# Kernel tuning notes

Hardware: AMD Instinct MI355X
Metric: run time of the kernel (lower is better)

Reference implementation:

```python
"""Hybrid bidirectional encoder trunk (DEPTH layers), run on two request groups with shared weights.

Each layer: h = RMSNorm(x); one combined input projection of h is partitioned into three parallel
head groups: (A) a multi-scale centred pooling mixer (4 channel groups, windows 2/4/8/16),
(B) bidirectional grouped-query self-attention with per-head RMS-normalised q/k and 2-D axial rotary
positions on a GRID_W-wide token grid, swept in 128-query blocks, and (C) 4-head cross-attention into
256 memory tokens. Every group has its own SiLU gate path from the same projection. Gated group outputs
are concatenated, passed through one output projection, RMS-normalised (sandwich norm) and added to x.

Inputs:  x_prompt (BATCH, SEQ, D_MODEL), x_sample (DEC_BATCH, DEC_SEQ, D_MODEL),
         mem_prompt (BATCH, 256, D_MODEL), mem_sample (DEC_BATCH, 256, D_MODEL), per-layer stacked weights.
Outputs: (y_prompt (BATCH, SEQ, D_MODEL), y_sample (DEC_BATCH, DEC_SEQ, D_MODEL)).
"""
import jax, jax.numpy as jnp
from jax import lax
import numpy as np

D_MODEL = 1024
BATCH = 16
SEQ = 2048
DEPTH = 2
DEC_BATCH = 4
DEC_SEQ = 4096

GRID_W = 64
N_MEM = 256
HEAD_DIM = 64
N_HEADS = 8
N_KV_HEADS = 2
ATTN_W = N_HEADS * HEAD_DIM
KV_W = N_KV_HEADS * HEAD_DIM
POOL_W = 256
POOL_WINDOWS = (2, 4, 8, 16)
POOL_GROUP = POOL_W // len(POOL_WINDOWS)
N_XHEADS = 4
XATTN_W = N_XHEADS * HEAD_DIM
MIX_W = POOL_W + ATTN_W + XATTN_W
IN_W = 2 * POOL_W + 2 * ATTN_W + 2 * KV_W + 2 * XATTN_W
Q_BLOCK = 128
ROPE_THETA = 10000.0
ROPE_PAIRS = HEAD_DIM // 4
EPS = 1e-6


def rms_norm(x, g):
    xf = x.astype(jnp.float32)
    y = xf * lax.rsqrt(jnp.mean(xf * xf, axis=-1, keepdims=True) + EPS)
    return (y * g.astype(jnp.float32)).astype(x.dtype)


def axial_rope(T):
    rows = T // GRID_W
    row = jnp.repeat(jnp.arange(rows), GRID_W).astype(jnp.float32)
    col = jnp.tile(jnp.arange(GRID_W), rows).astype(jnp.float32)
    freqs = ROPE_THETA ** (-jnp.arange(ROPE_PAIRS, dtype=jnp.float32) / ROPE_PAIRS)
    ang = jnp.stack([row[:, None] * freqs, col[:, None] * freqs], axis=1)
    return jnp.cos(ang), jnp.sin(ang)


def apply_rope(x, cos, sin):
    B, T, H, D = x.shape
    xr = x.astype(jnp.float32).reshape(B, T, H, 2, 2, ROPE_PAIRS)
    a, b = xr[..., 0, :], xr[..., 1, :]
    c, s = cos[None, :, None], sin[None, :, None]
    out = jnp.stack([a * c - b * s, b * c + a * s], axis=-2)
    return out.reshape(B, T, H, D).astype(x.dtype)


def multiscale_pool(u, pool_w, pool_scale):
    B, T, _ = u.shape
    uf = u.astype(jnp.float32)
    cs = jnp.concatenate([jnp.zeros((B, 1, POOL_W), jnp.float32), jnp.cumsum(uf, axis=1)], axis=1)
    t = jnp.arange(T)
    outs = []
    for g, w in enumerate(POOL_WINDOWS):
        lo = jnp.clip(t - w // 2, 0, T)
        hi = jnp.clip(t + w - w // 2, 0, T)
        sl = slice(g * POOL_GROUP, (g + 1) * POOL_GROUP)
        csg = cs[:, :, sl]
        cnt = (hi - lo).astype(jnp.float32)[None, :, None]
        mean = (jnp.take(csg, hi, axis=1) - jnp.take(csg, lo, axis=1)) / cnt
        d = (mean - uf[:, :, sl]).astype(u.dtype)
        outs.append(jnp.einsum('btc,cd->btd', d, pool_w[g]))
    return jnp.concatenate(outs, axis=-1) * pool_scale


def block_self_attention(q, k, v):
    B, T, H, D = q.shape
    G = H // N_KV_HEADS
    nb = T // Q_BLOCK
    qb = q.reshape(B, nb, Q_BLOCK, N_KV_HEADS, G, D).transpose(1, 0, 2, 3, 4, 5)
    scale = D ** -0.5

    def one_block(qblk):
        s = jnp.einsum('bqkgd,bskd->bkgqs', qblk, k, preferred_element_type=jnp.float32) * scale
        p = jax.nn.softmax(s, axis=-1)
        return jnp.einsum('bkgqs,bskd->bqkgd', p.astype(v.dtype), v)

    o = lax.map(one_block, qb)
    return o.transpose(1, 0, 2, 3, 4, 5).reshape(B, T, H * D)


def memory_attention(q, k, v):
    B, T, XH, D = q.shape
    s = jnp.einsum('bthd,bmhd->bhtm', q, k, preferred_element_type=jnp.float32) * (D ** -0.5)
    p = jax.nn.softmax(s, axis=-1)
    return jnp.einsum('bhtm,bmhd->bthd', p.astype(v.dtype), v).reshape(B, T, XH * D)


SPLITS = [int(i) for i in np.cumsum([POOL_W, POOL_W, ATTN_W, KV_W, KV_W, ATTN_W, XATTN_W])]


def hybrid_layer(x, mem, cos, sin, norm_pre, norm_post, w_in, pool_w, pool_scale,
                 q_norm, k_norm, mem_norm, w_mem_kv, w_out):
    B, T, _ = x.shape
    h = rms_norm(x, norm_pre)
    z = jnp.einsum('btd,de->bte', h, w_in)
    u_pool, g_pool, q, k, v, g_attn, q_x, g_x = jnp.split(z, SPLITS, axis=-1)

    pool_out = multiscale_pool(u_pool, pool_w, pool_scale) * jax.nn.silu(g_pool)

    q = apply_rope(rms_norm(q.reshape(B, T, N_HEADS, HEAD_DIM), q_norm), cos, sin)
    k = apply_rope(rms_norm(k.reshape(B, T, N_KV_HEADS, HEAD_DIM), k_norm), cos, sin)
    v = v.reshape(B, T, N_KV_HEADS, HEAD_DIM)
    attn_out = block_self_attention(q, k, v) * jax.nn.silu(g_attn)

    mh = rms_norm(mem, mem_norm)
    kv_m = jnp.einsum('bmd,de->bme', mh, w_mem_kv)
    k_m, v_m = jnp.split(kv_m, [XATTN_W], axis=-1)
    M = mem.shape[1]
    x_out = memory_attention(q_x.reshape(B, T, N_XHEADS, HEAD_DIM),
                             k_m.reshape(B, M, N_XHEADS, HEAD_DIM),
                             v_m.reshape(B, M, N_XHEADS, HEAD_DIM)) * jax.nn.silu(g_x)

    mix = jnp.concatenate([pool_out, attn_out, x_out], axis=-1)
    y = jnp.einsum('bte,ed->btd', mix, w_out)
    return x + rms_norm(y, norm_post)


def run_trunk(x, mem, norm_pre, norm_post, w_in, pool_w, pool_scale,
              q_norm, k_norm, mem_norm, w_mem_kv, w_out):
    cos, sin = axial_rope(x.shape[1])
    for l in range(DEPTH):
        x = hybrid_layer(x, mem, cos, sin, norm_pre[l], norm_post[l], w_in[l], pool_w[l], pool_scale[l],
                         q_norm[l], k_norm[l], mem_norm[l], w_mem_kv[l], w_out[l])
    return x


def setup_inputs(seed: int = 0) -> dict:
    key = jax.random.key(seed)
    ks = jax.random.split(key, 16)
    f32 = jnp.float32

    def gain(k, shape):
        return 1.0 + 0.02 * jax.random.normal(k, shape, f32)

    return {
        "x_prompt": jax.random.normal(ks[0], (BATCH, SEQ, D_MODEL), f32),
        "x_sample": jax.random.normal(ks[1], (DEC_BATCH, DEC_SEQ, D_MODEL), f32),
        "mem_prompt": jax.random.normal(ks[2], (BATCH, N_MEM, D_MODEL), f32),
        "mem_sample": jax.random.normal(ks[3], (DEC_BATCH, N_MEM, D_MODEL), f32),
        "norm_pre": gain(ks[4], (DEPTH, D_MODEL)),
        "norm_post": gain(ks[5], (DEPTH, D_MODEL)),
        "w_in": jax.random.normal(ks[6], (DEPTH, D_MODEL, IN_W), f32) * D_MODEL ** -0.5,
        "pool_w": jax.random.normal(ks[7], (DEPTH, len(POOL_WINDOWS), POOL_GROUP, POOL_GROUP), f32) * POOL_GROUP ** -0.5,
        "pool_scale": 1.0 + 0.1 * jax.random.normal(ks[8], (DEPTH, POOL_W), f32),
        "q_norm": gain(ks[9], (DEPTH, HEAD_DIM)),
        "k_norm": gain(ks[10], (DEPTH, HEAD_DIM)),
        "mem_norm": gain(ks[11], (DEPTH, D_MODEL)),
        "w_mem_kv": jax.random.normal(ks[12], (DEPTH, D_MODEL, 2 * XATTN_W), f32) * D_MODEL ** -0.5,
        "w_out": jax.random.normal(ks[13], (DEPTH, MIX_W, D_MODEL), f32) * MIX_W ** -0.5,
    }


def reference(x_prompt, x_sample, mem_prompt, mem_sample, norm_pre, norm_post, w_in, pool_w, pool_scale,
              q_norm, k_norm, mem_norm, w_mem_kv, w_out):
    y_prompt = run_trunk(x_prompt, mem_prompt, norm_pre, norm_post, w_in, pool_w, pool_scale,
                         q_norm, k_norm, mem_norm, w_mem_kv, w_out)
    y_sample = run_trunk(x_sample, mem_sample, norm_pre, norm_post, w_in, pool_w, pool_scale,
                         q_norm, k_norm, mem_norm, w_mem_kv, w_out)
    return (y_prompt, y_sample)
```

## Files before the change

kernel.hip:

```cpp
#include <hip/hip_runtime.h>
#include <hip/hip_cooperative_groups.h>
#include <stdint.h>
#include <cstdio>
namespace cg = cooperative_groups;

typedef unsigned short bf16_t;
typedef short bf16x8 __attribute__((ext_vector_type(8)));
typedef float f32x4 __attribute__((ext_vector_type(4)));
typedef float f32x16 __attribute__((ext_vector_type(16)));
typedef unsigned u32x4 __attribute__((ext_vector_type(4)));
typedef unsigned u32x2 __attribute__((ext_vector_type(2)));
typedef __bf16 bf16x2_t __attribute__((ext_vector_type(2)));
typedef float f32x2_t __attribute__((ext_vector_type(2)));
#define DI __device__ __forceinline__

constexpr int NTOK = 49152;
constexpr int NPROMPT = 32768;
constexpr int DM = 1024;
constexpr int INW = 2304;
constexpr int NMEMTOK = 5120;
constexpr int DEPTH = 2;
constexpr float EPS = 1e-6f;
constexpr float L2E = 1.4426950408889634f;

constexpr size_t OFF_H    = 0;
constexpr size_t OFF_Z    = OFF_H + (size_t)NTOK * DM * 2;
constexpr size_t OFF_VT   = OFF_Z + (size_t)NTOK * INW * 2;
constexpr size_t OFF_MIX  = OFF_VT + (size_t)NTOK * 128 * 2;
constexpr size_t OFF_WIN  = OFF_MIX + (size_t)NTOK * DM * 2;
constexpr size_t OFF_WOUT = OFF_WIN + (size_t)DEPTH * INW * DM * 2;
constexpr size_t OFF_WMEM = OFF_WOUT + (size_t)DEPTH * DM * DM * 2;
constexpr size_t OFF_PW   = OFF_WMEM + (size_t)DEPTH * 512 * DM * 2;
constexpr size_t OFF_MH   = OFF_PW + (size_t)DEPTH * 4 * 64 * 64 * 2;
constexpr size_t OFF_KM   = OFF_MH + (size_t)DEPTH * NMEMTOK * DM * 2;
constexpr size_t OFF_VMT  = OFF_KM + (size_t)DEPTH * NMEMTOK * 256 * 2;
constexpr size_t OFF_ROPE = OFF_VMT + (size_t)DEPTH * NMEMTOK * 256 * 2;
constexpr size_t OFF_BAR  = OFF_ROPE + 64 * 16 * 2 * 4;
constexpr size_t BAR_BYTES = 3456 * 4;
constexpr size_t WS_TOTAL = OFF_BAR + BAR_BYTES;

struct Params {
    const float* x_prompt; const float* x_sample; const float* mem_prompt; const float* mem_sample;
    const float* norm_pre; const float* norm_post; const float* w_in; const float* pool_w; const float* pool_scale;
    const float* q_norm; const float* k_norm; const float* mem_norm; const float* w_mem_kv; const float* w_out;
    float* out; unsigned char* ws;
    int phase_begin; int phase_end;
};

DI unsigned pk_bf16(float a, float b) {
    f32x2_t v = {a, b};
    bf16x2_t r = __builtin_convertvector(v, bf16x2_t);
    return __builtin_bit_cast(unsigned, r);
}
DI int opaque_tid() { int t = threadIdx.x; asm volatile("" : "+v"(t)); return t; }
DI void lds_barrier() { asm volatile("s_waitcnt lgkmcnt(0)\n\ts_barrier" ::: "memory"); }
DI float bflo(unsigned u) { return __uint_as_float(u << 16); }
DI float bfhi(unsigned u) { return __uint_as_float(u & 0xffff0000u); }
DI float wave_sum(float v) {
    v += __shfl_xor(v, 1); v += __shfl_xor(v, 2); v += __shfl_xor(v, 4);
    v += __shfl_xor(v, 8); v += __shfl_xor(v, 16); v += __shfl_xor(v, 32);
    return v;
}
DI float xhalf_max(float v) {
    auto r = __builtin_amdgcn_permlane32_swap(__float_as_uint(v), __float_as_uint(v), false, false);
    return fmaxf(__uint_as_float(r[0]), __uint_as_float(r[1]));
}
DI float silu_f(float x) { return x * __builtin_amdgcn_rcpf(1.0f + __builtin_amdgcn_exp2f(-x * L2E)); }
DI f32x4 mfma16(bf16x8 a, bf16x8 b, f32x4 c) { return __builtin_amdgcn_mfma_f32_16x16x32_bf16(a, b, c, 0, 0, 0); }
DI f32x16 mfma32(bf16x8 a, bf16x8 b, f32x16 c) { return __builtin_amdgcn_mfma_f32_32x32x16_bf16(a, b, c, 0, 0, 0); }

DI void transpose_tile(const float* __restrict__ src, int ldn, bf16_t* __restrict__ dst, int ldk, int k0, int n0, unsigned char* smem) {
    float* tile = (float*)smem;
    const int tid = opaque_tid();
    __syncthreads();
#pragma unroll
    for (int i = 0; i < 2; ++i) {
        const int id = tid + 512 * i, r = id >> 4, c4 = id & 15;
        const f32x4 v = *(const f32x4*)(src + (size_t)(k0 + r) * ldn + n0 + c4 * 4);
        tile[r * 65 + c4 * 4 + 0] = v[0]; tile[r * 65 + c4 * 4 + 1] = v[1]; tile[r * 65 + c4 * 4 + 2] = v[2]; tile[r * 65 + c4 * 4 + 3] = v[3];
    }
    __syncthreads();
    {
        const int n = tid >> 3, kc = tid & 7;
        float v[8];
#pragma unroll
        for (int j = 0; j < 8; ++j) v[j] = tile[(kc * 8 + j) * 65 + n];
        u32x4 o; o.x = pk_bf16(v[0], v[1]); o.y = pk_bf16(v[2], v[3]); o.z = pk_bf16(v[4], v[5]); o.w = pk_bf16(v[6], v[7]);
        *(u32x4*)(dst + (size_t)(n0 + n) * ldk + k0 + kc * 8) = o;
    }
}

struct RowIn { f32x4 v[4]; };
DI RowIn rms_row_load(const float* __restrict__ src, int lane) {
    RowIn r;
#pragma unroll
    for (int j = 0; j < 4; ++j) r.v[j] = *(const f32x4*)(src + j * 256 + lane * 4);
    return r;
}
DI void rms_row_finish(const RowIn& in, const float* __restrict__ g, bf16_t* __restrict__ dst, int lane) {
    f32x4 v[4]; float ss = 0.f;
#pragma unroll
    for (int j = 0; j < 4; ++j) { v[j] = in.v[j]; ss += v[j][0] * v[j][0] + v[j][1] * v[j][1] + v[j][2] * v[j][2] + v[j][3] * v[j][3]; }
    ss = wave_sum(ss);
    const float r = rsqrtf(ss * (1.0f / 1024.0f) + EPS);
#pragma unroll
    for (int j = 0; j < 4; ++j) {
        const f32x4 gg = *(const f32x4*)(g + j * 256 + lane * 4);
        u32x2 o; o.x = pk_bf16(v[j][0] * r * gg[0], v[j][1] * r * gg[1]); o.y = pk_bf16(v[j][2] * r * gg[2], v[j][3] * r * gg[3]);
        *(u32x2*)(dst + j * 256 + lane * 4) = o;
    }
}

DI void rope_entry(int idx, float* table) {
    const int n = idx >> 4, pp = idx & 15;
    double fd = 1.0;
    for (int i = 0; i < pp; ++i) fd *= 0.5623413251903491;
    const float f = (float)fd;
    const float a = (float)n * f;
    double r = (double)a;
    const double k = rint(r * 0.15915494309189535);
    r -= k * 6.283185307179586;
    const double r2 = r * r;
    double sn = r, cs = 1.0, ts = r, tc = 1.0;
    for (int i = 1; i <= 16; ++i) {
        tc = -tc * r2 / (double)((2 * i - 1) * (2 * i));
        ts = -ts * r2 / (double)((2 * i) * (2 * i + 1));
        cs += tc; sn += ts;
    }
    table[idx * 2] = (float)cs; table[idx * 2 + 1] = (float)sn;
}

struct EpiArgs {
    bf16_t* C;
    bf16_t* VT;
    const float* qn; const float* kn; const float* rope;
};

template <int MODE>
DI void gemm_tile(const bf16_t* __restrict__ A, const bf16_t* __restrict__ Bt, int m0, int n0, const EpiArgs& e, unsigned char* smem) {
    const int tid = opaque_tid(), lane = tid & 63, wave = tid >> 6;
    const int wm = wave >> 2, wn = wave & 3;
    const int lrow = tid >> 3, lc = tid & 7;
    const unsigned char* Ab = (const unsigned char*)(A + (size_t)m0 * 1024);
    const unsigned char* Bb = (const unsigned char*)(Bt + (size_t)n0 * 1024);
    const unsigned goff = (unsigned)(lrow * 1024 + lc * 8) * 2u;
#define GA(I, KT) (*(const u32x4*)(Ab + (goff + (unsigned)((I) * 131072 + (KT) * 128))))
#define GB(I, KT) (*(const u32x4*)(Bb + (goff + (unsigned)((I) * 131072 + (KT) * 128))))
    const int st_off = lrow * 128 + ((lc ^ ((lrow >> 1) & 7)) << 4);
    const int r16 = lane & 15, q4 = lane >> 4;
    const int fr_off = r16 * 128 + ((q4 ^ (r16 >> 1)) << 4);
    const int a_base = 32768 + (wn * 64) * 128;
    const int b_base = (wm * 128) * 128;
    constexpr int TI = 8;

    f32x4 acc[4][TI];
#pragma unroll
    for (int i = 0; i < 4; ++i)
#pragma unroll
        for (int j = 0; j < TI; ++j) acc[i][j] = (f32x4){0.f, 0.f, 0.f, 0.f};

    u32x4 ra[4], rb[4];
#define G_LOAD(KT) { _Pragma("unroll") for (int i = 0; i < 4; ++i) { ra[i] = GA(i, KT); rb[i] = GB(i, KT); } }
#define G_STORE(OFF) { _Pragma("unroll") for (int i = 0; i < 4; ++i) { *(u32x4*)(smem + (OFF) + st_off + i * 8192) = ra[i]; *(u32x4*)(smem + (OFF) + 32768 + st_off + i * 8192) = rb[i]; } }
#define G_STEP(CUR, NXT, KTL, DO_ST, DO_LD) { \
        { bf16x8 wf[4], tf[TI]; \
          _Pragma("unroll") for (int i = 0; i < 4; ++i) wf[i] = *(const bf16x8*)(smem + (CUR) + a_base + i * 2048 + fr_off); \
          _Pragma("unroll") for (int i = 0; i < 4; ++i) tf[i] = *(const bf16x8*)(smem + (CUR) + b_base + i * 2048 + fr_off); \
          _Pragma("unroll") for (int ti = 0; ti < TI; ++ti) { \
              if (ti == 1) { _Pragma("unroll") for (int i = 4; i < TI; ++i) tf[i] = *(const bf16x8*)(smem + (CUR) + b_base + i * 2048 + fr_off); } \
              _Pragma("unroll") for (int fi = 0; fi < 4; ++fi) acc[fi][ti] = mfma16(wf[fi], tf[ti], acc[fi][ti]); \
              if (DO_ST) { if (ti < 4) *(u32x4*)(smem + (NXT) + st_off + ti * 8192) = ra[ti]; else *(u32x4*)(smem + (NXT) + 32768 + st_off + (ti - 4) * 8192) = rb[ti - 4]; } \
              __builtin_amdgcn_sched_barrier(0); } } \
        { bf16x8 wf[4], tf[TI]; \
          _Pragma("unroll") for (int i = 0; i < 4; ++i) wf[i] = *(const bf16x8*)(smem + (CUR) + a_base + i * 2048 + (fr_off ^ 64)); \
          _Pragma("unroll") for (int i = 0; i < 4; ++i) tf[i] = *(const bf16x8*)(smem + (CUR) + b_base + i * 2048 + (fr_off ^ 64)); \
          _Pragma("unroll") for (int ti = 0; ti < TI; ++ti) { \
              if (ti == 1) { _Pragma("unroll") for (int i = 4; i < TI; ++i) tf[i] = *(const bf16x8*)(smem + (CUR) + b_base + i * 2048 + (fr_off ^ 64)); } \
              _Pragma("unroll") for (int fi = 0; fi < 4; ++fi) acc[fi][ti] = mfma16(wf[fi], tf[ti], acc[fi][ti]); \
              if (DO_LD) { if (ti < 4) ra[ti] = GA(ti, KTL); else rb[ti - 4] = GB(ti - 4, KTL); } \
              __builtin_amdgcn_sched_barrier(0); } } }
    G_LOAD(0);
    G_STORE(0);
    G_LOAD(1);
    lds_barrier();
    for (int kt = 0; kt < 14; kt += 2) {
        G_STEP(0, 65536, kt + 2, true, true);
        lds_barrier();
        G_STEP(65536, 0, kt + 3, true, true);
        lds_barrier();
    }
    G_STEP(0, 65536, 0, true, false);
    lds_barrier();
    G_STEP(65536, 0, 0, false, false);
    lds_barrier();
#undef G_LOAD
#undef G_STORE
#undef G_STEP
#undef GA
#undef GB

    const int cb = n0 + wn * 64;
    const int tokb = m0 + wm * 128 + r16;
    if (MODE == 1) {
#pragma unroll
        for (int ti = 0; ti < TI; ++ti) {
            bf16_t* rowp = e.C + (size_t)(tokb + ti * 16) * 1024 + cb + 4 * q4;
#pragma unroll
            for (int fi = 0; fi < 4; ++fi) {
                u32x2 o; o.x = pk_bf16(acc[fi][ti][0], acc[fi][ti][1]); o.y = pk_bf16(acc[fi][ti][2], acc[fi][ti][3]);
                *(u32x2*)(rowp + fi * 16) = o;
            }
        }
    } else if (MODE == 2) {
        if (cb < 256) {
#pragma unroll
            for (int ti = 0; ti < TI; ++ti) {
                bf16_t* rowp = e.C + (size_t)(tokb + ti * 16) * 256 + cb + 4 * q4;
#pragma unroll
                for (int fi = 0; fi < 4; ++fi) {
                    u32x2 o; o.x = pk_bf16(acc[fi][ti][0], acc[fi][ti][1]); o.y = pk_bf16(acc[fi][ti][2], acc[fi][ti][3]);
                    *(u32x2*)(rowp + fi * 16) = o;
                }
            }
        } else {
            const int hx = (cb - 256) >> 6;
#pragma unroll
            for (int ti = 0; ti < TI; ++ti) {
                const int mt = tokb + ti * 16, b = mt >> 8, m = mt & 255;
                bf16_t* bp = e.VT + ((size_t)(b * 4 + hx) * 64) * 256 + m;
#pragma unroll
                for (int fi = 0; fi < 4; ++fi)
#pragma unroll
                    for (int i = 0; i < 4; ++i) bp[(size_t)(fi * 16 + 4 * q4 + i) * 256] = (bf16_t)(pk_bf16(acc[fi][ti][i], 0.f) & 0xffffu);
            }
        }
    } else {
        if (cb >= 512 && cb < 1152) {
            const bool isq = cb < 1024;
            const float* gn = isq ? e.qn : e.kn;
            const float osc = isq ? 0.125f * L2E : 1.0f;
            f32x4 g[4];
#pragma unroll
            for (int fi = 0; fi < 4; ++fi) g[fi] = *(const f32x4*)(gn + fi * 16 + 4 * q4);
#pragma unroll
            for (int ti = 0; ti < TI; ++ti) {
                const int tok = tokb + ti * 16;
                float ss = 0.f;
#pragma unroll
                for (int fi = 0; fi < 4; ++fi)
#pragma unroll
                    for (int i = 0; i < 4; ++i) ss += acc[fi][ti][i] * acc[fi][ti][i];
                ss += __shfl_xor(ss, 16); ss += __shfl_xor(ss, 32);
                const float rinv = rsqrtf(ss * (1.0f / 64.0f) + EPS);
                const int t = (tok < NPROMPT) ? (tok & 2047) : (tok & 4095);
                const int rowi = t >> 6, coli = t & 63;
                const f32x4* rt = (const f32x4*)(e.rope + (rowi * 16 + 4 * q4) * 2);
                const f32x4* ct = (const f32x4*)(e.rope + (coli * 16 + 4 * q4) * 2);
                const f32x4 r01 = rt[0], r23 = rt[1], c01 = ct[0], c23 = ct[1];
                const float rc[4] = {r01[0], r01[2], r23[0], r23[2]}, rs[4] = {r01[1], r01[3], r23[1], r23[3]};
                const float cc[4] = {c01[0], c01[2], c23[0], c23[2]}, cs[4] = {c01[1], c01[3], c23[1], c23[3]};
                float o[4][4];
#pragma unroll
                for (int i = 0; i < 4; ++i) {
                    const float a0 = acc[0][ti][i] * rinv * g[0][i], b0 = acc[1][ti][i] * rinv * g[1][i];
                    const float a1 = acc[2][ti][i] * rinv * g[2][i], b1 = acc[3][ti][i] * rinv * g[3][i];
                    o[0][i] = (a0 * rc[i] - b0 * rs[i]) * osc; o[1][i] = (b0 * rc[i] + a0 * rs[i]) * osc;
                    o[2][i] = (a1 * cc[i] - b1 * cs[i]) * osc; o[3][i] = (b1 * cc[i] + a1 * cs[i]) * osc;
                }
                bf16_t* rowp = e.C + (size_t)tok * INW + cb + 4 * q4;
#pragma unroll
                for (int fi = 0; fi < 4; ++fi) {
                    u32x2 w; w.x = pk_bf16(o[fi][0], o[fi][1]); w.y = pk_bf16(o[fi][2], o[fi][3]);
                    *(u32x2*)(rowp + fi * 16) = w;
                }
            }
        } else if (cb >= 1152 && cb < 1280) {
            const int kvh = (cb - 1152) >> 6;
#pragma unroll
            for (int ti = 0; ti < TI; ++ti) {
                const int tok = tokb + ti * 16;
                bf16_t* bp; size_t T;
                if (tok < NPROMPT) { const int b = tok >> 11, t = tok & 2047; T = 2048; bp = e.VT + ((size_t)(b * 2 + kvh) * 64) * 2048 + t; }
                else { const int b = (tok - NPROMPT) >> 12, t = tok & 4095; T = 4096; bp = e.VT + (size_t)NPROMPT * 128 + ((size_t)(b * 2 + kvh) * 64) * 4096 + t; }
#pragma unroll
                for (int fi = 0; fi < 4; ++fi)
#pragma unroll
                    for (int i = 0; i < 4; ++i) bp[(size_t)(fi * 16 + 4 * q4 + i) * T] = (bf16_t)(pk_bf16(acc[fi][ti][i], 0.f) & 0xffffu);
            }
        } else {
            const int kind = (cb < 256) ? 0 : ((cb >= 1792 && cb < 2048) ? 2 : 1);
#pragma unroll
            for (int ti = 0; ti < TI; ++ti) {
                bf16_t* rowp = e.C + (size_t)(tokb + ti * 16) * INW + cb + 4 * q4;
#pragma unroll
                for (int fi = 0; fi < 4; ++fi) {
                    float v[4];
#pragma unroll
                    for (int i = 0; i < 4; ++i) { const float x = acc[fi][ti][i]; v[i] = (kind == 0) ? x : ((kind == 2) ? x * (0.125f * L2E) : silu_f(x)); }
                    u32x2 o; o.x = pk_bf16(v[0], v[1]); o.y = pk_bf16(v[2], v[3]);
                    *(u32x2*)(rowp + fi * 16) = o;
                }
            }
        }
    }
}

#define SB_() __builtin_amdgcn_sched_barrier(0)
#define KFRAG(KS, KB) (*(const bf16x8*)(kp + (KB) * 4096 + k_off + ((((KS) * 2 + h) ^ kswz) << 4)))
#define VFRAG(KK, DB) (*(const bf16x8*)(vp + (DB) * 4096 + v_off + ((((KK) * 2 + h) ^ vswz) << 4)))
#define EXP4(S, I0) { _Pragma("unroll") for (int i_ = (I0); i_ < (I0) + 4; ++i_) { S[i_] = __builtin_amdgcn_exp2f(S[i_] - mb); rs += S[i_]; } }
#define EXP4F(S, I0) { f32x2_t a_ = {S[(I0)], S[(I0) + 1]}, b_ = {S[(I0) + 2], S[(I0) + 3]}; \
        a_ = a_ - (f32x2_t){mb, mb}; b_ = b_ - (f32x2_t){mb, mb}; \
        S[(I0)] = __builtin_amdgcn_exp2f(a_.x); S[(I0) + 1] = __builtin_amdgcn_exp2f(a_.y); S[(I0) + 2] = __builtin_amdgcn_exp2f(b_.x); S[(I0) + 3] = __builtin_amdgcn_exp2f(b_.y); \
        rs2 += (f32x2_t){S[(I0)], S[(I0) + 1]} + (f32x2_t){S[(I0) + 2], S[(I0) + 3]}; }
#define EXPQ(S, I0) { if (FIXM) EXP4F(S, I0) else EXP4(S, I0) }
#define PACK8(S, I0) ({ u32x4 t_; t_.x = pk_bf16(S[(I0)], S[(I0) + 1]); t_.y = pk_bf16(S[(I0) + 2], S[(I0) + 3]); t_.z = pk_bf16(S[(I0) + 4], S[(I0) + 5]); t_.w = pk_bf16(S[(I0) + 6], S[(I0) + 7]); __builtin_bit_cast(bf16x8, t_); })
DI float max8(const f32x16& s, int i0, float mx) {
    mx = fmaxf(fmaxf(mx, s[i0]), s[i0 + 1]); mx = fmaxf(fmaxf(mx, s[i0 + 2]), s[i0 + 3]);
    mx = fmaxf(fmaxf(mx, s[i0 + 4]), s[i0 + 5]); mx = fmaxf(fmaxf(mx, s[i0 + 6]), s[i0 + 7]);
    return mx;
}
#define EXP2F(S, I0) { S[(I0)] = __builtin_amdgcn_exp2f(S[(I0)]); S[(I0) + 1] = __builtin_amdgcn_exp2f(S[(I0) + 1]); rs += S[(I0)] + S[(I0) + 1]; \
        asm volatile("" : "+v"(S[(I0)]), "+v"(S[(I0) + 1]), "+v"(rs)); }
#define PIN1(X) asm volatile("" : "+v"(X))
template <bool DO_PV, bool DO_QK>
DI void attn_step_fix(f32x16& s0, f32x16& s1, f32x16& n0, f32x16& n1, const bf16x8 (&pp)[4], bf16x8 (&pc)[4],
                      f32x16& o0, f32x16& o1, const float m, float& lsum, const bf16x8 (&qf)[4],
                      const unsigned char* kp, const unsigned char* vp, int k_off, int kswz, int v_off, int vswz, int h) {
    bf16x8 va0, vb0, va1, vb1, va2, vb2, va3, vb3, ka0, kb0, ka1, kb1, ka2, kb2, ka3, kb3;
    float rs = 0.f;
    if (DO_PV) { va0 = VFRAG(0, 0); vb0 = VFRAG(0, 1); va1 = VFRAG(1, 0); vb1 = VFRAG(1, 1); }
    EXP2F(s0, 0);  if (DO_PV) { o0 = mfma32(va0, pp[0], o0); va2 = VFRAG(2, 0); vb2 = VFRAG(2, 1); } SB_();
    EXP2F(s0, 2);  if (DO_PV) { o1 = mfma32(vb0, pp[0], o1); va3 = VFRAG(3, 0); vb3 = VFRAG(3, 1); } SB_();
    EXP2F(s0, 4);  if (DO_PV) { o0 = mfma32(va1, pp[1], o0); } if (DO_QK) { ka0 = KFRAG(0, 0); kb0 = KFRAG(0, 1); } SB_();
    EXP2F(s0, 6);  if (DO_PV) { o1 = mfma32(vb1, pp[1], o1); } if (DO_QK) { ka1 = KFRAG(1, 0); kb1 = KFRAG(1, 1); } SB_();
    EXP2F(s0, 8);  if (DO_PV) { o0 = mfma32(va2, pp[2], o0); } SB_();
    EXP2F(s0, 10); if (DO_PV) { o1 = mfma32(vb2, pp[2], o1); } pc[0] = PACK8(s0, 0); PIN1(pc[0]); SB_();
    EXP2F(s0, 12); if (DO_PV) { o0 = mfma32(va3, pp[3], o0); } SB_();
    EXP2F(s0, 14); if (DO_PV) { o1 = mfma32(vb3, pp[3], o1); } SB_();
    EXP2F(s1, 0);  if (DO_QK) { n0 = mfma32(ka0, qf[0], (f32x16){0.f, 0.f, 0.f, 0.f, 0.f, 0.f, 0.f, 0.f, 0.f, 0.f, 0.f, 0.f, 0.f, 0.f, 0.f, 0.f}); ka2 = KFRAG(2, 0); kb2 = KFRAG(2, 1); } pc[1] = PACK8(s0, 8); PIN1(pc[1]); SB_();
    EXP2F(s1, 2);  if (DO_QK) { n1 = mfma32(kb0, qf[0], (f32x16){0.f, 0.f, 0.f, 0.f, 0.f, 0.f, 0.f, 0.f, 0.f, 0.f, 0.f, 0.f, 0.f, 0.f, 0.f, 0.f}); ka3 = KFRAG(3, 0); kb3 = KFRAG(3, 1); } SB_();
    EXP2F(s1, 4);  if (DO_QK) { n0 = mfma32(ka1, qf[1], n0); } SB_();
    EXP2F(s1, 6);  if (DO_QK) { n1 = mfma32(kb1, qf[1], n1); } SB_();
    EXP2F(s1, 8);  if (DO_QK) { n0 = mfma32(ka2, qf[2], n0); } pc[2] = PACK8(s1, 0); PIN1(pc[2]); SB_();
    EXP2F(s1, 10); if (DO_QK) { n1 = mfma32(kb2, qf[2], n1); } SB_();
    EXP2F(s1, 12); if (DO_QK) { n0 = mfma32(ka3, qf[3], n0); } SB_();
    EXP2F(s1, 14); if (DO_QK) { n1 = mfma32(kb3, qf[3], n1); } pc[3] = PACK8(s1, 8); PIN1(pc[3]);
    lsum += rs;
    SB_();
}
template <bool DO_PV, bool DO_QK, bool FIXM>
DI void attn_step(f32x16& s0, f32x16& s1, f32x16& n0, f32x16& n1, const bf16x8 (&pp)[4], bf16x8 (&pc)[4],
                  f32x16& o0, f32x16& o1, float& m, float& lsum, const bf16x8 (&qf)[4],
                  const unsigned char* kp, const unsigned char* vp, int k_off, int kswz, int v_off, int vswz, int h) {
    if (FIXM) { attn_step_fix<DO_PV, DO_QK>(s0, s1, n0, n1, pp, pc, o0, o1, m, lsum, qf, kp, vp, k_off, kswz, v_off, vswz, h); return; }
    bf16x8 va0, vb0, va1, vb1, va2, vb2, va3, vb3, ka0, kb0, ka1, kb1, ka2, kb2, ka3, kb3;
    if (DO_PV) { va0 = VFRAG(0, 0); vb0 = VFRAG(0, 1); va1 = VFRAG(1, 0); vb1 = VFRAG(1, 1); }
    float mx = s0[0];
    if (DO_PV) o0 = mfma32(va0, pp[0], o0);
    if (!FIXM) mx = max8(s0, 0, mx);
    SB_();
    if (DO_PV) { o1 = mfma32(vb0, pp[0], o1); va2 = VFRAG(2, 0); vb2 = VFRAG(2, 1); }
    if (!FIXM) mx = max8(s0, 8, mx);
    SB_();
    if (DO_PV) { o0 = mfma32(va1, pp[1], o0); va3 = VFRAG(3, 0); vb3 = VFRAG(3, 1); }
    if (!FIXM) mx = max8(s1, 0, mx);
    SB_();
    if (DO_PV) o1 = mfma32(vb1, pp[1], o1);
    bool need = false; float alpha = 1.0f;
    if (!FIXM) {
        mx = max8(s1, 8, mx);
        mx = xhalf_max(mx);
        need = mx > m + 8.0f;
        const float mnew = need ? mx : m;
        alpha = __builtin_amdgcn_exp2f(m - mnew);
        m = mnew;
    }
    const float mb = m;
    float rs = 0.f; f32x2_t rs2 = {0.f, 0.f};
    SB_();
    if (DO_PV) o0 = mfma32(va2, pp[2], o0);
    if (DO_QK) { ka0 = KFRAG(0, 0); kb0 = KFRAG(0, 1); }
    EXPQ(s0, 0);
    SB_();
    if (DO_PV) o1 = mfma32(vb2, pp[2], o1);
    if (DO_QK) { ka1 = KFRAG(1, 0); kb1 = KFRAG(1, 1); }
    EXPQ(s0, 4);
    SB_();
    if (DO_PV) o0 = mfma32(va3, pp[3], o0);
    EXPQ(s0, 8);
    SB_();
    if (DO_PV) o1 = mfma32(vb3, pp[3], o1);
    EXPQ(s0, 12);
    SB_();
    if (DO_QK) { n0 = mfma32(ka0, qf[0], (f32x16){0.f, 0.f, 0.f, 0.f, 0.f, 0.f, 0.f, 0.f, 0.f, 0.f, 0.f, 0.f, 0.f, 0.f, 0.f, 0.f}); ka2 = KFRAG(2, 0); kb2 = KFRAG(2, 1); }
    EXPQ(s1, 0);
    SB_();
    if (DO_QK) { n1 = mfma32(kb0, qf[0], (f32x16){0.f, 0.f, 0.f, 0.f, 0.f, 0.f, 0.f, 0.f, 0.f, 0.f, 0.f, 0.f, 0.f, 0.f, 0.f, 0.f}); ka3 = KFRAG(3, 0); kb3 = KFRAG(3, 1); }
    EXPQ(s1, 4);
    SB_();
    if (DO_QK) n0 = mfma32(ka1, qf[1], n0);
    EXPQ(s1, 8);
    SB_();
    if (DO_QK) n1 = mfma32(kb1, qf[1], n1);
    EXPQ(s1, 12);
    SB_();
    if (DO_QK) n0 = mfma32(ka2, qf[2], n0);
    pc[0] = PACK8(s0, 0);
    SB_();
    if (DO_QK) n1 = mfma32(kb2, qf[2], n1);
    pc[1] = PACK8(s0, 8);
    SB_();
    if (DO_QK) n0 = mfma32(ka3, qf[3], n0);
    pc[2] = PACK8(s1, 0);
    SB_();
    if (DO_QK) n1 = mfma32(kb3, qf[3], n1);
    pc[3] = PACK8(s1, 8);
    if (FIXM) lsum += rs2.x + rs2.y; else lsum = lsum * alpha + rs;
    SB_();
    if (!FIXM) {
        if (__builtin_amdgcn_ballot_w64(need)) {
#pragma unroll
            for (int i = 0; i < 16; ++i) { o0[i] *= alpha; o1[i] *= alpha; }
        }
    }
}

template <bool FIXM>
DI void attn_item(const bf16_t* __restrict__ Q, int ldq, const bf16_t* __restrict__ K, int ldk, const bf16_t* __restrict__ VT, int ldv,
                  int nkeys, bf16_t* __restrict__ O, const bf16_t* __restrict__ G, unsigned char* smem, float mfix) {
    const int tid = opaque_tid(), lane = tid & 63, wave = tid >> 6;
    const int r = lane & 31, h = lane >> 5;
    bf16x8 qf[4];
    {
        const bf16_t* qp = Q + (size_t)(wave * 32 + r) * ldq + h * 8;
#pragma unroll
        for (int ks = 0; ks < 4; ++ks) qf[ks] = *(const bf16x8*)(qp + ks * 16);
    }
    const int lrow = tid >> 3, lc = tid & 7;
    const bf16_t* Kg = K + (size_t)lrow * ldk + lc * 8;
    const bf16_t* Vg = VT + (size_t)lrow * ldv + lc * 8;
    const int st_off = lrow * 128 + ((lc ^ ((lrow >> 1) & 7)) << 4);
    const int pr = (r & ~12) | ((r & 4) << 1) | ((r & 8) >> 1);
    const int kswz = (pr >> 1) & 7, vswz = (r >> 1) & 7;
    const int k_off = pr * 128, v_off = r * 128;
    const int nt = nkeys >> 6;

    f32x16 o0, o1, sa0, sa1, sb0, sb1;
#pragma unroll
    for (int i = 0; i < 16; ++i) { o0[i] = 0.f; o1[i] = 0.f; }
    float m = FIXM ? mfix : -1e30f, lsum = 0.f;
    bf16x8 pa[4], pb[4];

    u32x4 rk, rv;
#define A_LOAD(U) { const int kt_ = ((U) + 2 < nt) ? (U) + 2 : nt - 1; rk = *(const u32x4*)(Kg + (size_t)(kt_ * 64) * ldk); rv = *(const u32x4*)(Vg + (U) * 64); }
#define A_STORE(OFF) { *(u32x4*)(smem + (OFF) + st_off) = rk; *(u32x4*)(smem + (OFF) + 8192 + st_off) = rv; }
    rk = *(const u32x4*)(Kg); rv = *(const u32x4*)(Kg + (size_t)64 * ldk);
    __syncthreads();
    A_STORE(16384);
    A_LOAD(0);
    A_STORE(0);
    A_LOAD(1);
    lds_barrier();
    {
        const unsigned char* kp = smem + 16384;
        sa0 = mfma32(KFRAG(0, 0), qf[0], (f32x16){0.f, 0.f, 0.f, 0.f, 0.f, 0.f, 0.f, 0.f, 0.f, 0.f, 0.f, 0.f, 0.f, 0.f, 0.f, 0.f});
        sa1 = mfma32(KFRAG(0, 1), qf[0], (f32x16){0.f, 0.f, 0.f, 0.f, 0.f, 0.f, 0.f, 0.f, 0.f, 0.f, 0.f, 0.f, 0.f, 0.f, 0.f, 0.f});
#pragma unroll
        for (int ks = 1; ks < 4; ++ks) { sa0 = mfma32(KFRAG(ks, 0), qf[ks], sa0); sa1 = mfma32(KFRAG(ks, 1), qf[ks], sa1); }
    }
    attn_step<false, true, FIXM>(sa0, sa1, sb0, sb1, pb, pa, o0, o1, m, lsum, qf, smem + 16384 + 8192, smem, k_off, kswz, v_off, vswz, h);
    lds_barrier();
    for (int t = 1; t < nt - 1; t += 2) {
        A_STORE(16384);
        A_LOAD(t + 1);
        SB_();
        attn_step<true, true, FIXM>(sb0, sb1, sa0, sa1, pa, pb, o0, o1, m, lsum, qf, smem, smem + 8192, k_off, kswz, v_off, vswz, h);
        lds_barrier();
        A_STORE(0);
        A_LOAD(t + 2);
        SB_();
        attn_step<true, true, FIXM>(sa0, sa1, sb0, sb1, pb, pa, o0, o1, m, lsum, qf, smem + 16384, smem + 16384 + 8192, k_off, kswz, v_off, vswz, h);
        lds_barrier();
    }
    A_STORE(16384);
    const bf16_t* gp = G + (size_t)(wave * 32 + r) * INW + 4 * h;
    u32x2 gga[4], ggb[4];
#pragma unroll
    for (int gq = 0; gq < 4; ++gq) { gga[gq] = *(const u32x2*)(gp + 8 * gq); ggb[gq] = *(const u32x2*)(gp + 32 + 8 * gq); }
    SB_();
    attn_step<true, false, FIXM>(sb0, sb1, sa0, sa1, pa, pb, o0, o1, m, lsum, qf, smem, smem + 8192, k_off, kswz, v_off, vswz, h);
    lds_barrier();
    {
        const unsigned char* vp = smem + 16384 + 8192;
#pragma unroll
        for (int kk = 0; kk < 4; ++kk) { o0 = mfma32(VFRAG(kk, 0), pb[kk], o0); o1 = mfma32(VFRAG(kk, 1), pb[kk], o1); }
    }
#undef A_LOAD
#undef A_STORE
    const float lt = lsum + __shfl_xor(lsum, 32);
    const float inv = 1.0f / lt;
    bf16_t* op = O + (size_t)(wave * 32 + r) * 1024 + 4 * h;
#pragma unroll
    for (int gq = 0; gq < 4; ++gq) {
        {
            const u32x2 gg = gga[gq];
            u32x2 w;
            w.x = pk_bf16(o0[4 * gq] * inv * bflo(gg.x), o0[4 * gq + 1] * inv * bfhi(gg.x));
            w.y = pk_bf16(o0[4 * gq + 2] * inv * bflo(gg.y), o0[4 * gq + 3] * inv * bfhi(gg.y));
            *(u32x2*)(op + 8 * gq) = w;
        }
        {
            const u32x2 gg = ggb[gq];
            u32x2 w;
            w.x = pk_bf16(o1[4 * gq] * inv * bflo(gg.x), o1[4 * gq + 1] * inv * bfhi(gg.x));
            w.y = pk_bf16(o1[4 * gq + 2] * inv * bflo(gg.y), o1[4 * gq + 3] * inv * bfhi(gg.y));
            *(u32x2*)(op + 32 + 8 * gq) = w;
        }
    }
}

DI void cross_item(const bf16_t* __restrict__ Q, const bf16_t* __restrict__ K, const bf16_t* __restrict__ VT,
                   bf16_t* __restrict__ O, const bf16_t* __restrict__ G, unsigned char* smem) {
    const int tid = opaque_tid(), lane = tid & 63, wave = tid >> 6;
    const int r = lane & 31, h = lane >> 5;
    bf16x8 qf[4];
    {
        const bf16_t* qp = Q + (size_t)(wave * 32 + r) * INW + h * 8;
#pragma unroll
        for (int ks = 0; ks < 4; ++ks) qf[ks] = *(const bf16x8*)(qp + ks * 16);
    }
    const int lrow = tid >> 3, lc = tid & 7;
    const int st_off = lrow * 128 + ((lc ^ ((lrow >> 1) & 7)) << 4);
    {
        u32x4 kk[4], vv[4];
#pragma unroll
        for (int i = 0; i < 4; ++i) { kk[i] = *(const u32x4*)(K + (size_t)(lrow + 64 * i) * 256 + lc * 8); vv[i] = *(const u32x4*)(VT + (size_t)lrow * 256 + (i * 8 + lc) * 8); }
        __syncthreads();
#pragma unroll
        for (int i = 0; i < 4; ++i) { *(u32x4*)(smem + i * 16384 + st_off) = kk[i]; *(u32x4*)(smem + i * 16384 + 8192 + st_off) = vv[i]; }
    }
    const bf16_t* gp = G + (size_t)(wave * 32 + r) * INW + 4 * h;
    u32x2 gga[4], ggb[4];
#pragma unroll
    for (int gq = 0; gq < 4; ++gq) { gga[gq] = *(const u32x2*)(gp + 8 * gq); ggb[gq] = *(const u32x2*)(gp + 32 + 8 * gq); }
    __syncthreads();
    const int pr = (r & ~12) | ((r & 4) << 1) | ((r & 8) >> 1);
    const int kswz = (pr >> 1) & 7, vswz = (r >> 1) & 7;
    const int k_off = pr * 128, v_off = r * 128;
    f32x16 o0, o1;
#pragma unroll
    for (int i = 0; i < 16; ++i) { o0[i] = 0.f; o1[i] = 0.f; }
    float m = -1e30f, lsum = 0.f;
#pragma unroll 1
    for (int kt = 0; kt < 4; ++kt) {
        const unsigned char* kp = smem + kt * 16384;
        const unsigned char* vp = kp + 8192;
        f32x16 s0, s1;
        s0 = mfma32(KFRAG(0, 0), qf[0], (f32x16){0.f, 0.f, 0.f, 0.f, 0.f, 0.f, 0.f, 0.f, 0.f, 0.f, 0.f, 0.f, 0.f, 0.f, 0.f, 0.f});
        s1 = mfma32(KFRAG(0, 1), qf[0], (f32x16){0.f, 0.f, 0.f, 0.f, 0.f, 0.f, 0.f, 0.f, 0.f, 0.f, 0.f, 0.f, 0.f, 0.f, 0.f, 0.f});
#pragma unroll
        for (int ks = 1; ks < 4; ++ks) { s0 = mfma32(KFRAG(ks, 0), qf[ks], s0); s1 = mfma32(KFRAG(ks, 1), qf[ks], s1); }
        float mx = s0[0];
        mx = max8(s0, 0, mx); mx = max8(s0, 8, mx); mx = max8(s1, 0, mx); mx = max8(s1, 8, mx);
        mx = xhalf_max(mx);
        const float mnew = fmaxf(m, mx);
        const float alpha = __builtin_amdgcn_exp2f(m - mnew);
        m = mnew;
        const float mb = mnew;
        float rs = 0.f;
#pragma unroll
        for (int i = 0; i < 16; ++i) { s0[i] = __builtin_amdgcn_exp2f(s0[i] - mb); s1[i] = __builtin_amdgcn_exp2f(s1[i] - mb); rs += s0[i] + s1[i]; }
        lsum = lsum * alpha + rs;
#pragma unroll
        for (int i = 0; i < 16; ++i) { o0[i] *= alpha; o1[i] *= alpha; }
        bf16x8 pf[4];
        pf[0] = PACK8(s0, 0); pf[1] = PACK8(s0, 8); pf[2] = PACK8(s1, 0); pf[3] = PACK8(s1, 8);
#pragma unroll
        for (int kk2 = 0; kk2 < 4; ++kk2) { o0 = mfma32(VFRAG(kk2, 0), pf[kk2], o0); o1 = mfma32(VFRAG(kk2, 1), pf[kk2], o1); }
    }
    const float lt = lsum + __shfl_xor(lsum, 32);
    const float inv = 1.0f / lt;
    bf16_t* op = O + (size_t)(wave * 32 + r) * 1024 + 4 * h;
#pragma unroll
    for (int gq = 0; gq < 4; ++gq) {
        {
            const u32x2 gg = gga[gq];
            u32x2 w;
            w.x = pk_bf16(o0[4 * gq] * inv * bflo(gg.x), o0[4 * gq + 1] * inv * bfhi(gg.x));
            w.y = pk_bf16(o0[4 * gq + 2] * inv * bflo(gg.y), o0[4 * gq + 3] * inv * bfhi(gg.y));
            *(u32x2*)(op + 8 * gq) = w;
        }
        {
            const u32x2 gg = ggb[gq];
            u32x2 w;
            w.x = pk_bf16(o1[4 * gq] * inv * bflo(gg.x), o1[4 * gq + 1] * inv * bfhi(gg.x));
            w.y = pk_bf16(o1[4 * gq + 2] * inv * bflo(gg.y), o1[4 * gq + 3] * inv * bfhi(gg.y));
            *(u32x2*)(op + 32 + 8 * gq) = w;
        }
    }
}

DI void pool_item(const bf16_t* __restrict__ Z, const bf16_t* __restrict__ PWT, const float* __restrict__ pscale, bf16_t* __restrict__ MIX,
                  int tokg0, unsigned char* smem) {
    const int tid = opaque_tid(), lane = tid & 63, wave = tid >> 6;
    const int T = (tokg0 < NPROMPT) ? 2048 : 4096;
    const int t0 = tokg0 & (T - 1);
    constexpr int RS = 528;
    const int g = wave & 3, half = 1 << g;
    const int r16 = lane & 15, q4 = lane >> 4;
    const bf16_t* pw = PWT + (size_t)g * 4096 + r16 * 64 + q4 * 8;
    bf16x8 wfr[4][2]; f32x4 psr[4]; u32x2 ggr[2][4];
#pragma unroll
    for (int fi = 0; fi < 4; ++fi) {
        psr[fi] = *(const f32x4*)(pscale + g * 64 + fi * 16 + 4 * q4);
#pragma unroll
        for (int ks = 0; ks < 2; ++ks) wfr[fi][ks] = *(const bf16x8*)(pw + fi * 16 * 64 + ks * 32);
#pragma unroll
        for (int t2 = 0; t2 < 2; ++t2) ggr[t2][fi] = *(const u32x2*)(Z + ((size_t)tokg0 + ((wave >> 2) * 2 + t2) * 16 + r16) * INW + 256 + g * 64 + fi * 16 + 4 * q4);
    }
    __syncthreads();
    for (int id = tid; id < 80 * 32; id += 512) {
        const int rr = id >> 5, c = id & 31;
        const int t = t0 - 8 + rr;
        u32x4 v = (u32x4){0u, 0u, 0u, 0u};
        if (t >= 0 && t < T) v = *(const u32x4*)(Z + (size_t)(tokg0 - 8 + rr) * INW + c * 8);
        *(u32x4*)(smem + rr * RS + c * 16) = v;
    }
    __syncthreads();
    {
        const int th = wave >> 2;
        bf16x8 df[2][2];
#pragma unroll
        for (int t2 = 0; t2 < 2; ++t2)
#pragma unroll
            for (int ks = 0; ks < 2; ++ks) {
                const int tl = (th * 2 + t2) * 16 + r16, t = t0 + tl;
                const int lo = max(t - half, 0), hi = min(t + half, T);
                const float icnt = 1.0f / (float)(hi - lo);
                float s[8];
#pragma unroll
                for (int j = 0; j < 8; ++j) s[j] = 0.f;
                const unsigned char* bp = smem + (tl + 8 - half) * RS + (g * 64 + ks * 32 + q4 * 8) * 2;
                for (int j = 0; j < 2 * half; ++j) {
                    const u32x4 v = *(const u32x4*)(bp + j * RS);
                    s[0] += bflo(v.x); s[1] += bfhi(v.x); s[2] += bflo(v.y); s[3] += bfhi(v.y);
                    s[4] += bflo(v.z); s[5] += bfhi(v.z); s[6] += bflo(v.w); s[7] += bfhi(v.w);
                }
                const u32x4 c = *(const u32x4*)(bp + half * RS);
                u32x4 o;
                o.x = pk_bf16(s[0] * icnt - bflo(c.x), s[1] * icnt - bfhi(c.x));
                o.y = pk_bf16(s[2] * icnt - bflo(c.y), s[3] * icnt - bfhi(c.y));
                o.z = pk_bf16(s[4] * icnt - bflo(c.z), s[5] * icnt - bfhi(c.z));
                o.w = pk_bf16(s[6] * icnt - bflo(c.w), s[7] * icnt - bfhi(c.w));
                df[t2][ks] = __builtin_bit_cast(bf16x8, o);
            }
        f32x4 acc[4][2];
#pragma unroll
        for (int i = 0; i < 4; ++i)
#pragma unroll
            for (int j = 0; j < 2; ++j) acc[i][j] = (f32x4){0.f, 0.f, 0.f, 0.f};
#pragma unroll
        for (int fi = 0; fi < 4; ++fi)
#pragma unroll
            for (int ks = 0; ks < 2; ++ks) {
                const bf16x8 wf = wfr[fi][ks];
#pragma unroll
                for (int t2 = 0; t2 < 2; ++t2) acc[fi][t2] = mfma16(wf, df[t2][ks], acc[fi][t2]);
            }
#pragma unroll
        for (int t2 = 0; t2 < 2; ++t2) {
            const size_t tok = (size_t)tokg0 + (th * 2 + t2) * 16 + r16;
#pragma unroll
            for (int fi = 0; fi < 4; ++fi) {
                const int n = g * 64 + fi * 16 + 4 * q4;
                const f32x4 ps = psr[fi];
                const u32x2 gg = ggr[t2][fi];
                u32x2 w;
                w.x = pk_bf16(acc[fi][t2][0] * ps[0] * bflo(gg.x), acc[fi][t2][1] * ps[1] * bfhi(gg.x));
                w.y = pk_bf16(acc[fi][t2][2] * ps[2] * bflo(gg.y), acc[fi][t2][3] * ps[3] * bfhi(gg.y));
                *(u32x2*)(MIX + tok * 1024 + n) = w;
            }
        }
    }
}

struct PostIn { u32x4 yv[2]; f32x4 xv[4]; };
DI PostIn post_row_load(const float* __restrict__ xsrc, const bf16_t* __restrict__ yh, int lane) {
    PostIn r;
#pragma unroll
    for (int j = 0; j < 2; ++j) r.yv[j] = *(const u32x4*)(yh + j * 512 + lane * 8);
#pragma unroll
    for (int j = 0; j < 2; ++j) { r.xv[2 * j] = *(const f32x4*)(xsrc + j * 512 + lane * 8); r.xv[2 * j + 1] = *(const f32x4*)(xsrc + j * 512 + lane * 8 + 4); }
    return r;
}
DI void post_row_finish(const PostIn& in, bf16_t* __restrict__ yh, const float* __restrict__ gpost, const float* __restrict__ gpre_next,
                        float* __restrict__ xdst, bool last, int lane) {
    u32x4 yv[2]; f32x4 xv[4];
#pragma unroll
    for (int j = 0; j < 2; ++j) yv[j] = in.yv[j];
#pragma unroll
    for (int j = 0; j < 4; ++j) xv[j] = in.xv[j];
    float y[16];
#pragma unroll
    for (int j = 0; j < 2; ++j) {
        y[8 * j + 0] = bflo(yv[j].x); y[8 * j + 1] = bfhi(yv[j].x); y[8 * j + 2] = bflo(yv[j].y); y[8 * j + 3] = bfhi(yv[j].y);
        y[8 * j + 4] = bflo(yv[j].z); y[8 * j + 5] = bfhi(yv[j].z); y[8 * j + 6] = bflo(yv[j].w); y[8 * j + 7] = bfhi(yv[j].w);
    }
    float ss = 0.f;
#pragma unroll
    for (int i = 0; i < 16; ++i) ss += y[i] * y[i];
    ss = wave_sum(ss);
    const float r = rsqrtf(ss * (1.0f / 1024.0f) + EPS);
    float xn[16]; float ss2 = 0.f;
#pragma unroll
    for (int j = 0; j < 2; ++j) {
        const f32x4 g0 = *(const f32x4*)(gpost + j * 512 + lane * 8), g1 = *(const f32x4*)(gpost + j * 512 + lane * 8 + 4);
#pragma unroll
        for (int i = 0; i < 4; ++i) {
            xn[8 * j + i] = xv[2 * j][i] + y[8 * j + i] * r * g0[i];
            xn[8 * j + 4 + i] = xv[2 * j + 1][i] + y[8 * j + 4 + i] * r * g1[i];
        }
    }
#pragma unroll
    for (int i = 0; i < 16; ++i) ss2 += xn[i] * xn[i];
#pragma unroll
    for (int j = 0; j < 2; ++j) {
        *(f32x4*)(xdst + j * 512 + lane * 8) = (f32x4){xn[8 * j], xn[8 * j + 1], xn[8 * j + 2], xn[8 * j + 3]};
        *(f32x4*)(xdst + j * 512 + lane * 8 + 4) = (f32x4){xn[8 * j + 4], xn[8 * j + 5], xn[8 * j + 6], xn[8 * j + 7]};
    }
    if (!last) {
        ss2 = wave_sum(ss2);
        const float r2 = rsqrtf(ss2 * (1.0f / 1024.0f) + EPS);
#pragma unroll
        for (int j = 0; j < 2; ++j) {
            const f32x4 g0 = *(const f32x4*)(gpre_next + j * 512 + lane * 8), g1 = *(const f32x4*)(gpre_next + j * 512 + lane * 8 + 4);
            u32x4 o;
            o.x = pk_bf16(xn[8 * j] * r2 * g0[0], xn[8 * j + 1] * r2 * g0[1]);
            o.y = pk_bf16(xn[8 * j + 2] * r2 * g0[2], xn[8 * j + 3] * r2 * g0[3]);
            o.z = pk_bf16(xn[8 * j + 4] * r2 * g1[0], xn[8 * j + 5] * r2 * g1[1]);
            o.w = pk_bf16(xn[8 * j + 6] * r2 * g1[2], xn[8 * j + 7] * r2 * g1[3]);
            *(u32x4*)(yh + j * 512 + lane * 8) = o;
        }
    }
}

#define XB_TMO      128
#define XB_XCNT(j)  (256  + 64 * (j))
#define XB_XSUB(j)  (1280 + 64 * (j))
#define XB_XGEN(j)  (2304 + 64 * (j))
#define XB_TOP      3328
#define XB_TOPGEN   3392
#define XCD_BAR_WORDS 3456
#define XB_SPIN_CAP (1u << 18)
#define LAS __attribute__((address_space(3)))
DI unsigned xb_ld(unsigned* p)              { return __hip_atomic_load(p, __ATOMIC_RELAXED, __HIP_MEMORY_SCOPE_AGENT); }
DI unsigned xb_add(unsigned* p, unsigned v) { return __hip_atomic_fetch_add(p, v, __ATOMIC_RELAXED, __HIP_MEMORY_SCOPE_AGENT); }
DI unsigned xb_xcc_id() { return (unsigned)__builtin_amdgcn_s_getreg((3 << 11) | 20) & 0xFu; }
#define XB_SPIN(cond, bar) do { unsigned _sp = 0; while (cond) { __builtin_amdgcn_s_sleep(1); \
    if ((++_sp & 255u) == 0u) { if (xb_ld(&(bar)[XB_TMO])) break; if (_sp > XB_SPIN_CAP) { atomicAdd(&(bar)[XB_TMO], 1u); break; } } } } while (0)
struct XcdBarrier { unsigned* bar; unsigned x; volatile LAS unsigned* st; };
DI XcdBarrier xcd_barrier_post(unsigned* bar, volatile LAS unsigned* st) {
    XcdBarrier b; b.bar = bar; b.x = xb_xcc_id(); b.st = st;
    if (threadIdx.x == 0) (void)xb_add(&bar[XB_XCNT(b.x)], 1u);
    return b;
}
DI void xcd_barrier_complete(unsigned* bar, unsigned x, unsigned& nloc, unsigned& nx) {
    const unsigned G = gridDim.x * gridDim.y * gridDim.z;
    unsigned sum, cnt, mine, sp = 0u;
    for (;;) {
        sum = 0u; cnt = 0u; mine = 0u;
#pragma unroll
        for (unsigned j = 0; j < 16; ++j) { const unsigned c = xb_ld(&bar[XB_XCNT(j)]); sum += c; cnt += (c > 0u) ? 1u : 0u; mine = (j == x) ? c : mine; }
        if (sum == G) break;
        __builtin_amdgcn_s_sleep(1);
        if ((++sp & 255u) == 0u) { if (xb_ld(&bar[XB_TMO])) break; if (sp > XB_SPIN_CAP) { atomicAdd(&bar[XB_TMO], 1u); break; } }
    }
    nloc = mine > 0u ? mine : 1u; nx = cnt > 0u ? cnt : 1u;
}
DI void xcd_barrier(const XcdBarrier& b) {
    asm volatile("s_waitcnt vmcnt(0)" ::: "memory");
    __syncthreads();
    if (threadIdx.x == 0) {
        unsigned* bar = b.bar;
        __builtin_amdgcn_s_waitcnt(0);
        unsigned nloc = b.st[0], nx = b.st[1];
        if (nloc == 0u) { xcd_barrier_complete(bar, b.x, nloc, nx); b.st[0] = nloc; b.st[1] = nx; }
        const unsigned old = xb_add(&bar[XB_XSUB(b.x)], 1u);
        const unsigned gen = old / nloc;
        if (old + 1u == (gen + 1u) * nloc) {
            __builtin_amdgcn_fence(__ATOMIC_RELEASE, "agent");
            asm volatile("s_waitcnt vmcnt(0)" ::: "memory");
            const unsigned og = xb_add(&bar[XB_TOP], 1u);
            const unsigned tg = og / nx;
            if (og + 1u == (tg + 1u) * nx) xb_add(&bar[XB_TOPGEN], 1u);
            else XB_SPIN(xb_ld(&bar[XB_TOPGEN]) == tg, bar);
            __builtin_amdgcn_fence(__ATOMIC_ACQUIRE, "agent");
            xb_add(&bar[XB_XGEN(b.x)], 1u);
            asm volatile("s_waitcnt vmcnt(0)" ::: "memory");
        } else {
            XB_SPIN(xb_ld(&bar[XB_XGEN(b.x)]) == gen, bar);
            __builtin_amdgcn_fence(__ATOMIC_ACQUIRE, "agent");
            asm volatile("s_waitcnt vmcnt(0)" ::: "memory");
        }
    }
    __syncthreads();
}

__global__ void __launch_bounds__(512, 2) fwd_megakernel(Params p) {
    __shared__ __attribute__((aligned(16))) unsigned char smem[131072];
    __shared__ uint4 xb_words;
    cg::grid_group grid = cg::this_grid();
    const int nb = gridDim.x, bid = blockIdx.x;
    if (threadIdx.x == 0) xb_words = make_uint4(0u, 0u, 0u, 0u);
    __syncthreads();
    XcdBarrier xb = xcd_barrier_post((unsigned*)(p.ws + OFF_BAR), (volatile LAS unsigned*)&xb_words);
    if (p.phase_end > 1000) grid.sync();
    for (int ph = p.phase_begin; ph < p.phase_end; ++ph) {
        const int tid = opaque_tid(), lane = tid & 63, wave = tid >> 6;
        unsigned char* ws = p.ws;
        bf16_t* H = (bf16_t*)(ws + OFF_H);
        bf16_t* Z = (bf16_t*)(ws + OFF_Z);
        bf16_t* VT = (bf16_t*)(ws + OFF_VT);
        bf16_t* MIX = (bf16_t*)(ws + OFF_MIX);
        bf16_t* WIN = (bf16_t*)(ws + OFF_WIN);
        bf16_t* WOUT = (bf16_t*)(ws + OFF_WOUT);
        bf16_t* WMEM = (bf16_t*)(ws + OFF_WMEM);
        bf16_t* PW = (bf16_t*)(ws + OFF_PW);
        bf16_t* MH = (bf16_t*)(ws + OFF_MH);
        bf16_t* KM = (bf16_t*)(ws + OFF_KM);
        bf16_t* VMT = (bf16_t*)(ws + OFF_VMT);
        float* ROPE = (float*)(ws + OFF_ROPE);
        if (ph == 0) {
            for (int i = bid; i < 1928; i += nb) {
                if (i < 1152) { const int l = i / 576, j = i % 576, kt = j / 36, ntile = j % 36;
                    transpose_tile(p.w_in + (size_t)l * DM * INW, INW, WIN + (size_t)l * INW * DM, DM, kt * 64, ntile * 64, smem);
                } else if (i < 1664) { const int ii = i - 1152, l = ii / 256, j = ii % 256, kt = j / 16, ntile = j % 16;
                    transpose_tile(p.w_out + (size_t)l * DM * DM, DM, WOUT + (size_t)l * DM * DM, DM, kt * 64, ntile * 64, smem);
                } else if (i < 1920) { const int ii = i - 1664, l = ii / 128, j = ii % 128, kt = j / 8, ntile = j % 8;
                    transpose_tile(p.w_mem_kv + (size_t)l * DM * 512, 512, WMEM + (size_t)l * 512 * DM, DM, kt * 64, ntile * 64, smem);
                } else { const int ii = i - 1920;
                    transpose_tile(p.pool_w + (size_t)ii * 4096, 64, PW + (size_t)ii * 4096, 64, 0, 0, smem);
                }
            }
            {
                constexpr int NR = NTOK + 2 * NMEMTOK;
                auto desc = [&](int i, const float*& src, const float*& g, bf16_t*& dst) {
                    if (i < NTOK) { src = (i < NPROMPT) ? p.x_prompt + (size_t)i * DM : p.x_sample + (size_t)(i - NPROMPT) * DM; g = p.norm_pre; dst = H + (size_t)i * DM; }
                    else { const int ii = i - NTOK, l = ii / NMEMTOK, mt = ii % NMEMTOK;
                           src = (mt < 4096) ? p.mem_prompt + (size_t)mt * DM : p.mem_sample + (size_t)(mt - 4096) * DM; g = p.mem_norm + l * DM; dst = MH + ((size_t)l * NMEMTOK + mt) * DM; }
                };
                int i = bid * 8 + wave;
                if (i < NR) {
                    const float *s, *g; bf16_t* d; desc(i, s, g, d);
                    RowIn cur = rms_row_load(s, lane);
                    for (; i < NR; i += nb * 8) {
                        const int in = (i + nb * 8 < NR) ? i + nb * 8 : NR - 1;
                        const float *s2, *g2; bf16_t* d2; desc(in, s2, g2, d2);
                        const RowIn nxt = rms_row_load(s2, lane);
                        rms_row_finish(cur, g, d, lane);
                        cur = nxt; g = g2; d = d2;
                    }
                }
            }
            for (int i = bid * 512 + tid; i < 1024; i += nb * 512) rope_entry(i, ROPE);
        } else {
            const int l = (ph - 1) >> 2, sub = (ph - 1) & 3;
            if (sub == 0) {
                EpiArgs e; e.C = Z; e.VT = VT; e.qn = p.q_norm + l * 64; e.kn = p.k_norm + l * 64; e.rope = ROPE;
                const bf16_t* Wl = WIN + (size_t)l * INW * DM;
                EpiArgs e2; e2.C = KM + (size_t)l * NMEMTOK * 256; e2.VT = VMT + (size_t)l * NMEMTOK * 256; e2.qn = nullptr; e2.kn = nullptr; e2.rope = nullptr;
                const bf16_t* Wm = WMEM + (size_t)l * 512 * DM;
                const bf16_t* Am = MH + (size_t)l * NMEMTOK * DM;
                for (int i = bid; i < 1728 + 40; i += nb) {
                    if (i < 1728) {
                        const int j = i >> 3, mg = j / 72, rem = j % 72;
                        const int mt = (i & 7) * 24 + mg * 8 + (rem & 7), ntile = rem >> 3;
                        gemm_tile<0>(H, Wl, mt * 256, ntile * 256, e, smem);
                    } else {
                        const int j = i - 1728;
                        gemm_tile<2>(Am, Wm, (j >> 1) * 256, (j & 1) * 256, e2, smem);
                    }
                }
            } else if (sub == 1) {
                float gq = fabsf(p.q_norm[l * 64 + lane]), gk = fabsf(p.k_norm[l * 64 + lane]);
#pragma unroll
                for (int o = 1; o < 64; o <<= 1) { gq = fmaxf(gq, __shfl_xor(gq, o)); gk = fmaxf(gk, __shfl_xor(gk, o)); }
                const float mfix = 8.0f * gq * gk * 1.02f * L2E;
                const bool fixm = mfix < 28.0f;
                for (int i = bid; i < 3072; i += nb) {
                    if (i < 1536) {
                        int b, kvh, j, T; size_t tok0, vtb;
                        if (i < 512) { const int R = i >> 8, ip = i & 255, grp = ip & 7; j = R * 32 + (ip >> 3); b = grp >> 1; kvh = grp & 1; T = 4096;
                            tok0 = (size_t)NPROMPT + (size_t)b * 4096; vtb = (size_t)NPROMPT * 128 + ((size_t)(b * 2 + kvh) * 64) * 4096; }
                        else { const int ii = i - 512, R = ii >> 8, ip = ii & 255, grp = R * 8 + (ip & 7); j = ip >> 3; b = grp >> 1; kvh = grp & 1; T = 2048;
                            tok0 = (size_t)b * 2048; vtb = ((size_t)(b * 2 + kvh) * 64) * 2048; }
                        const int qblk = j >> 2, head = kvh * 4 + (j & 3);
                        const size_t q0 = tok0 + (size_t)qblk * 256;
                        if (fixm) attn_item<true>(Z + q0 * INW + 512 + head * 64, INW, Z + tok0 * INW + 1024 + kvh * 64, INW, VT + vtb, T, T,
                                  MIX + q0 * 1024 + 256 + head * 64, Z + q0 * INW + 1280 + head * 64, smem, mfix);
                        else attn_item<false>(Z + q0 * INW + 512 + head * 64, INW, Z + tok0 * INW + 1024 + kvh * 64, INW, VT + vtb, T, T,
                                  MIX + q0 * 1024 + 256 + head * 64, Z + q0 * INW + 1280 + head * 64, smem, 0.f);
                    } else if (i < 2304) {
                        const int ii = i - 1536, qb = ii >> 2, hx = ii & 3;
                        const size_t q0 = (size_t)qb * 256;
                        const int b = (q0 < NPROMPT) ? (int)(q0 >> 11) : 16 + (int)((q0 - NPROMPT) >> 12);
cross_item(Z + q0 * INW + 1792 + hx * 64, KM + ((size_t)l * NMEMTOK + (size_t)b * 256) * 256 + hx * 64,
                                   VMT + (size_t)l * NMEMTOK * 256 + ((size_t)(b * 4 + hx) * 64) * 256,
                                   MIX + q0 * 1024 + 768 + hx * 64, Z + q0 * INW + 2048 + hx * 64, smem);
                    } else {
                        pool_item(Z, PW + (size_t)l * 4 * 4096, p.pool_scale + l * 256, MIX, (i - 2304) * 64, smem);
                    }
                }
            } else if (sub == 2) {
                EpiArgs e; e.C = H; e.VT = nullptr; e.qn = nullptr; e.kn = nullptr; e.rope = nullptr;
                const bf16_t* Wl = WOUT + (size_t)l * DM * DM;
                for (int i = bid; i < 768; i += nb) {
                    const int j = i >> 3, mg = j >> 5, rem = j & 31;
                    const int mt = (i & 7) * 24 + mg * 8 + (rem & 7), ntile = rem >> 3;
                    gemm_tile<1>(MIX, Wl, mt * 256, ntile * 256, e, smem);
                }
            } else {
                const bool last = (l == DEPTH - 1);
                auto xsrc = [&](int i) -> const float* {
                    return (l == 0) ? ((i < NPROMPT) ? p.x_prompt + (size_t)i * DM : p.x_sample + (size_t)(i - NPROMPT) * DM) : p.out + (size_t)i * DM; };
                int i = bid * 8 + wave;
                if (i < NTOK) {
                    PostIn cur = post_row_load(xsrc(i), H + (size_t)i * DM, lane);
                    for (; i < NTOK; i += nb * 8) {
                        const int in = (i + nb * 8 < NTOK) ? i + nb * 8 : i;
                        const PostIn nxt = post_row_load(xsrc(in), H + (size_t)in * DM, lane);
                        post_row_finish(cur, H + (size_t)i * DM, p.norm_post + l * DM, p.norm_pre + (last ? l : l + 1) * DM, p.out + (size_t)i * DM, last, lane);
                        cur = nxt;
                    }
                }
            }
        }
        if (ph + 1 < p.phase_end) xcd_barrier(xb);
    }
}

extern "C" void kernel_launch(void* const* d_in, const int* in_sizes, int n_in, void* d_out, int out_size, void* d_ws, size_t ws_size,
                              hipStream_t stream) {
    static int grid_blocks = 0;
    if (!grid_blocks) {
        int dev = 0, cus = 0, per_cu = 0;
        hipGetDevice(&dev);
        hipDeviceGetAttribute(&cus, hipDeviceAttributeMultiprocessorCount, dev);
        hipOccupancyMaxActiveBlocksPerMultiprocessor(&per_cu, fwd_megakernel, 512, 0);
        if (per_cu > 1) per_cu = 1;
        if (per_cu < 1) per_cu = 1;
        grid_blocks = cus * per_cu;
    }
    Params p{};
    p.x_prompt = (const float*)d_in[0]; p.x_sample = (const float*)d_in[1]; p.mem_prompt = (const float*)d_in[2]; p.mem_sample = (const float*)d_in[3];
    p.norm_pre = (const float*)d_in[4]; p.norm_post = (const float*)d_in[5]; p.w_in = (const float*)d_in[6]; p.pool_w = (const float*)d_in[7];
    p.pool_scale = (const float*)d_in[8]; p.q_norm = (const float*)d_in[9]; p.k_norm = (const float*)d_in[10]; p.mem_norm = (const float*)d_in[11];
    p.w_mem_kv = (const float*)d_in[12]; p.w_out = (const float*)d_in[13];
    p.out = (float*)d_out; p.ws = (unsigned char*)d_ws;
    p.phase_begin = 0; p.phase_end = 1 + 4 * DEPTH;
    if (ws_size < WS_TOTAL) { fprintf(stderr, "workspace too small: %zu < %zu\n", ws_size, (size_t)WS_TOTAL); return; }
    hipMemsetAsync((unsigned char*)d_ws + OFF_BAR, 0, BAR_BYTES, stream);
    void* args[] = {&p};
    hipError_t e = hipLaunchCooperativeKernel((void*)fwd_megakernel, dim3(grid_blocks), dim3(512), args, 0, stream);
    if (e != hipSuccess) fprintf(stderr, "cooperative launch failed: %s (grid %d)\n", hipGetErrorString(e), grid_blocks);
}
```

Before: 1.779 ms.

## Rewrite GEMM tile main loop with direct global-to-LDS loads and 8-wave ping-pong

Replaces the register-staged double-buffered GEMM mainloop with global_load_lds async copies into a 4-slot swizzled LDS layout. The tile is split into 2x2 quadrants, with explicit ds_read_b128, waitcnt, barriers and setprio interleaved around the MFMA blocks. The intent is to free VGPRs and overlap the global fetch with the matrix math. Because the per-wave output mapping changes, the epilogues are reworked, and the q/k RMS sum-of-squares is now combined across waves through LDS. Wave reductions also switch from shfl_xor to DPP and permlane swaps, and tid/lane variables are scoped more tightly.

```diff
diff --git a/kernel.hip b/kernel.hip
--- a/kernel.hip
+++ b/kernel.hip
@@ -56,9 +56,19 @@
 DI void lds_barrier() { asm volatile("s_waitcnt lgkmcnt(0)\n\ts_barrier" ::: "memory"); }
 DI float bflo(unsigned u) { return __uint_as_float(u << 16); }
 DI float bfhi(unsigned u) { return __uint_as_float(u & 0xffff0000u); }
+template <int CTRL> DI float dppf(float v) { return __uint_as_float(__builtin_amdgcn_update_dpp(0u, __float_as_uint(v), CTRL, 0xf, 0xf, true)); }
+DI float x16_add(float v) { auto r = __builtin_amdgcn_permlane16_swap(__float_as_uint(v), __float_as_uint(v), false, false); return __uint_as_float(r[0]) + __uint_as_float(r[1]); }
+DI float x32_add(float v) { auto r = __builtin_amdgcn_permlane32_swap(__float_as_uint(v), __float_as_uint(v), false, false); return __uint_as_float(r[0]) + __uint_as_float(r[1]); }
+DI float x16_max(float v) { auto r = __builtin_amdgcn_permlane16_swap(__float_as_uint(v), __float_as_uint(v), false, false); return fmaxf(__uint_as_float(r[0]), __uint_as_float(r[1])); }
+DI float x32_max(float v) { auto r = __builtin_amdgcn_permlane32_swap(__float_as_uint(v), __float_as_uint(v), false, false); return fmaxf(__uint_as_float(r[0]), __uint_as_float(r[1])); }
 DI float wave_sum(float v) {
-    v += __shfl_xor(v, 1); v += __shfl_xor(v, 2); v += __shfl_xor(v, 4);
-    v += __shfl_xor(v, 8); v += __shfl_xor(v, 16); v += __shfl_xor(v, 32);
+    v += dppf<0xB1>(v); v += dppf<0x4E>(v); v += dppf<0x141>(v); v += dppf<0x140>(v);
+    v = x16_add(v); v = x32_add(v);
+    return v;
+}
+DI float wave_max(float v) {
+    v = fmaxf(v, dppf<0xB1>(v)); v = fmaxf(v, dppf<0x4E>(v)); v = fmaxf(v, dppf<0x141>(v)); v = fmaxf(v, dppf<0x140>(v));
+    v = x16_max(v); v = x32_max(v);
     return v;
 }
 DI float xhalf_max(float v) {
@@ -136,170 +146,238 @@
     const float* qn; const float* kn; const float* rope;
 };
 
+DI int g8_lds_byte(int r, int c) { const int st = (r >> 4) * 2 + (c >> 5), rr = r & 15, cc = c & 31, ob = rr * 64 + cc * 2; return st * 1024 + (ob ^ (((ob >> 9) & 1) << 5)); }
+DI void g8_stage_rc(int b, int& R, int& C) { const int st = b >> 10, sb = b & 1023, swz = sb ^ (((sb >> 9) & 1) << 5); R = (st >> 1) * 16 + (swz >> 6); C = (st & 1) * 32 + ((swz & 63) >> 1); }
+
 template <int MODE>
 DI void gemm_tile(const bf16_t* __restrict__ A, const bf16_t* __restrict__ Bt, int m0, int n0, const EpiArgs& e, unsigned char* smem) {
+    constexpr int K = 1024, BK = 64, HALF = 128, HTB = 16384, nt = K / BK;
     const int tid = opaque_tid(), lane = tid & 63, wave = tid >> 6;
-    const int wm = wave >> 2, wn = wave & 3;
-    const int lrow = tid >> 3, lc = tid & 7;
-    const unsigned char* Ab = (const unsigned char*)(A + (size_t)m0 * 1024);
-    const unsigned char* Bb = (const unsigned char*)(Bt + (size_t)n0 * 1024);
-    const unsigned goff = (unsigned)(lrow * 1024 + lc * 8) * 2u;
-#define GA(I, KT) (*(const u32x4*)(Ab + (goff + (unsigned)((I) * 131072 + (KT) * 128))))
-#define GB(I, KT) (*(const u32x4*)(Bb + (goff + (unsigned)((I) * 131072 + (KT) * 128))))
-    const int st_off = lrow * 128 + ((lc ^ ((lrow >> 1) & 7)) << 4);
-    const int r16 = lane & 15, q4 = lane >> 4;
-    const int fr_off = r16 * 128 + ((q4 ^ (r16 >> 1)) << 4);
-    const int a_base = 32768 + (wn * 64) * 128;
-    const int b_base = (wm * 128) * 128;
-    constexpr int TI = 8;
-
-    f32x4 acc[4][TI];
-#pragma unroll
-    for (int i = 0; i < 4; ++i)
-#pragma unroll
-        for (int j = 0; j < TI; ++j) acc[i][j] = (f32x4){0.f, 0.f, 0.f, 0.f};
-
-    u32x4 ra[4], rb[4];
-#define G_LOAD(KT) { _Pragma("unroll") for (int i = 0; i < 4; ++i) { ra[i] = GA(i, KT); rb[i] = GB(i, KT); } }
-#define G_STORE(OFF) { _Pragma("unroll") for (int i = 0; i < 4; ++i) { *(u32x4*)(smem + (OFF) + st_off + i * 8192) = ra[i]; *(u32x4*)(smem + (OFF) + 32768 + st_off + i * 8192) = rb[i]; } }
-#define G_STEP(CUR, NXT, KTL, DO_ST, DO_LD) { \
-        { bf16x8 wf[4], tf[TI]; \
-          _Pragma("unroll") for (int i = 0; i < 4; ++i) wf[i] = *(const bf16x8*)(smem + (CUR) + a_base + i * 2048 + fr_off); \
-          _Pragma("unroll") for (int i = 0; i < 4; ++i) tf[i] = *(const bf16x8*)(smem + (CUR) + b_base + i * 2048 + fr_off); \
-          _Pragma("unroll") for (int ti = 0; ti < TI; ++ti) { \
-              if (ti == 1) { _Pragma("unroll") for (int i = 4; i < TI; ++i) tf[i] = *(const bf16x8*)(smem + (CUR) + b_base + i * 2048 + fr_off); } \
-              _Pragma("unroll") for (int fi = 0; fi < 4; ++fi) acc[fi][ti] = mfma16(wf[fi], tf[ti], acc[fi][ti]); \
-              if (DO_ST) { if (ti < 4) *(u32x4*)(smem + (NXT) + st_off + ti * 8192) = ra[ti]; else *(u32x4*)(smem + (NXT) + 32768 + st_off + (ti - 4) * 8192) = rb[ti - 4]; } \
-              __builtin_amdgcn_sched_barrier(0); } } \
-        { bf16x8 wf[4], tf[TI]; \
-          _Pragma("unroll") for (int i = 0; i < 4; ++i) wf[i] = *(const bf16x8*)(smem + (CUR) + a_base + i * 2048 + (fr_off ^ 64)); \
-          _Pragma("unroll") for (int i = 0; i < 4; ++i) tf[i] = *(const bf16x8*)(smem + (CUR) + b_base + i * 2048 + (fr_off ^ 64)); \
-          _Pragma("unroll") for (int ti = 0; ti < TI; ++ti) { \
-              if (ti == 1) { _Pragma("unroll") for (int i = 4; i < TI; ++i) tf[i] = *(const bf16x8*)(smem + (CUR) + b_base + i * 2048 + (fr_off ^ 64)); } \
-              _Pragma("unroll") for (int fi = 0; fi < 4; ++fi) acc[fi][ti] = mfma16(wf[fi], tf[ti], acc[fi][ti]); \
-              if (DO_LD) { if (ti < 4) ra[ti] = GA(ti, KTL); else rb[ti - 4] = GB(ti - 4, KTL); } \
-              __builtin_amdgcn_sched_barrier(0); } } }
-    G_LOAD(0);
-    G_STORE(0);
-    G_LOAD(1);
-    lds_barrier();
-    for (int kt = 0; kt < 14; kt += 2) {
-        G_STEP(0, 65536, kt + 2, true, true);
-        lds_barrier();
-        G_STEP(65536, 0, kt + 3, true, true);
-        lds_barrier();
-    }
-    G_STEP(0, 65536, 0, true, false);
-    lds_barrier();
-    G_STEP(65536, 0, 0, false, false);
-    lds_barrier();
-#undef G_LOAD
-#undef G_STORE
-#undef G_STEP
-#undef GA
-#undef GB
-
-    const int cb = n0 + wn * 64;
-    const int tokb = m0 + wm * 128 + r16;
+    const int wr = wave >> 2, wc = wave & 3, fr = lane & 15, fq = lane >> 4;
+    int sR0, sC0, sR1, sC1;
+    g8_stage_rc(tid * 16, sR0, sC0); g8_stage_rc(tid * 16 + 8192, sR1, sC1);
+    const unsigned so0b = (unsigned)(sR0 * K + sC0) * 2u, so1b = (unsigned)(sR1 * K + sC1) * 2u;
+    __attribute__((address_space(3))) unsigned char* lds = (__attribute__((address_space(3))) unsigned char*)smem;
+#define G8_SA(b, h) (((b) * 2 + (h)) * HTB)
+#define G8_SB(b, h) ((4 + (b) * 2 + (h)) * HTB)
+#define G8_STAGE(POFF, BASE, br, kt) { const unsigned char* g_ = (const unsigned char*)((BASE) + (size_t)(br) * K + (kt) * BK); \
+        __builtin_amdgcn_global_load_lds((const __attribute__((address_space(1))) unsigned*)(g_ + so0b), (__attribute__((address_space(3))) unsigned*)(lds + (POFF) + tid * 16), 16, 0, 0); \
+        __builtin_amdgcn_global_load_lds((const __attribute__((address_space(1))) unsigned*)(g_ + so1b), (__attribute__((address_space(3))) unsigned*)(lds + (POFF) + tid * 16 + 8192), 16, 0, 0); }
+    const int lane_off = (fr * 64 + fq * 16) ^ ((fr >> 3) << 5);
+    const unsigned ldsA = (unsigned)(size_t)lds + (unsigned)(lane_off + wr * 8192);
+    const unsigned ldsB = (unsigned)(size_t)lds + (unsigned)(lane_off + wc * 4096);
+#define G8_DSR(dst, addr, OFF) asm volatile("ds_read_b128 %0, %1 offset:" #OFF : "=v"(dst) : "v"(addr))
+#define G8_LDA(dst, b, h) { const unsigned a_ = ldsA + G8_SA(b, h); \
+        G8_DSR(dst[0][0], a_, 0); G8_DSR(dst[0][1], a_, 1024); G8_DSR(dst[1][0], a_, 2048); G8_DSR(dst[1][1], a_, 3072); \
+        G8_DSR(dst[2][0], a_, 4096); G8_DSR(dst[2][1], a_, 5120); G8_DSR(dst[3][0], a_, 6144); G8_DSR(dst[3][1], a_, 7168); }
+#define G8_LDB(dst, b, h) { const unsigned a_ = ldsB + G8_SB(b, h); \
+        G8_DSR(dst[0][0], a_, 0); G8_DSR(dst[0][1], a_, 1024); G8_DSR(dst[1][0], a_, 2048); G8_DSR(dst[1][1], a_, 3072); }
+#define G8_TIE_A(AT) asm volatile("s_waitcnt lgkmcnt(0)" : "+v"(AT[0][0]), "+v"(AT[0][1]), "+v"(AT[1][0]), "+v"(AT[1][1]), "+v"(AT[2][0]), "+v"(AT[2][1]), "+v"(AT[3][0]), "+v"(AT[3][1]) :: "memory")
+#define G8_TIE_B(BX) asm volatile("s_waitcnt lgkmcnt(0)" : "+v"(BX[0][0]), "+v"(BX[0][1]), "+v"(BX[1][0]), "+v"(BX[1][1]) :: "memory")
+#define G8_MMA(ai, bj, AT, BX) { __builtin_amdgcn_s_setprio(1); \
+        _Pragma("unroll") for (int m = 0; m < 4; ++m) _Pragma("unroll") for (int n = 0; n < 2; ++n) _Pragma("unroll") for (int k = 0; k < 2; ++k) \
+            acc[ai][bj][m][n] = mfma16(BX[n][k], AT[m][k], acc[ai][bj][m][n]); \
+        __builtin_amdgcn_s_setprio(0); }
+#define G8_WV(n) asm volatile("s_waitcnt vmcnt(" #n ")" ::: "memory")
+#define G8_WL(n) asm volatile("s_waitcnt lgkmcnt(" #n ")" ::: "memory")
+#define G8_BAR __builtin_amdgcn_s_barrier()
+#define G8_SCHED __builtin_amdgcn_sched_barrier(0)
+    f32x4 acc[2][2][4][2];
+#pragma unroll
+    for (int a = 0; a < 2; ++a)
+#pragma unroll
+        for (int b = 0; b < 2; ++b)
+#pragma unroll
+            for (int m = 0; m < 4; ++m)
+#pragma unroll
+                for (int n = 0; n < 2; ++n) acc[a][b][m][n] = (f32x4){0.f, 0.f, 0.f, 0.f};
+    bf16x8 At[4][2], B0[2][2], B1[2][2];
+    __syncthreads();
+    G8_STAGE(G8_SB(0, 0), Bt, n0, 0); G8_STAGE(G8_SA(0, 0), A, m0, 0);
+    G8_STAGE(G8_SB(0, 1), Bt, n0 + HALF, 0); G8_STAGE(G8_SA(0, 1), A, m0 + HALF, 0);
+    if (wr == 1) G8_BAR;
+    G8_WV(4); G8_BAR;
+    G8_STAGE(G8_SB(1, 0), Bt, n0, 1); G8_STAGE(G8_SA(1, 0), A, m0, 1); G8_STAGE(G8_SB(1, 1), Bt, n0 + HALF, 1);
+    G8_WV(6); G8_BAR;
+    for (int t = 0; t < nt - 2; t += 2) {
+        G8_LDB(B0, 0, 0); G8_SCHED; G8_LDA(At, 0, 0); G8_STAGE(G8_SA(1, 1), A, m0 + HALF, t + 1);
+        G8_WL(8); G8_BAR; G8_TIE_B(B0); G8_TIE_A(At); G8_MMA(0, 0, At, B0); G8_BAR; G8_SCHED;
+        G8_LDB(B1, 0, 1); G8_STAGE(G8_SB(0, 0), Bt, n0, t + 2);
+        G8_BAR; G8_TIE_B(B1); G8_MMA(0, 1, At, B1); G8_BAR;
+        G8_LDA(At, 0, 1); G8_STAGE(G8_SA(0, 0), A, m0, t + 2);
+        G8_BAR; G8_TIE_A(At); G8_MMA(1, 0, At, B0); G8_BAR; G8_SCHED;
+        G8_STAGE(G8_SB(0, 1), Bt, n0 + HALF, t + 2);
+        G8_WV(6); G8_BAR; G8_MMA(1, 1, At, B1); G8_BAR;
+        G8_LDB(B0, 1, 0); G8_SCHED; G8_LDA(At, 1, 0); G8_STAGE(G8_SA(0, 1), A, m0 + HALF, t + 2);
+        G8_WL(8); G8_BAR; G8_TIE_B(B0); G8_TIE_A(At); G8_MMA(0, 0, At, B0); G8_BAR; G8_SCHED;
+        G8_LDB(B1, 1, 1); G8_STAGE(G8_SB(1, 0), Bt, n0, t + 3);
+        G8_BAR; G8_TIE_B(B1); G8_MMA(0, 1, At, B1); G8_BAR;
+        G8_LDA(At, 1, 1); G8_STAGE(G8_SA(1, 0), A, m0, t + 3);
+        G8_BAR; G8_TIE_A(At); G8_MMA(1, 0, At, B0); G8_BAR; G8_SCHED;
+        G8_STAGE(G8_SB(1, 1), Bt, n0 + HALF, t + 3);
+        G8_WV(6); G8_BAR; G8_MMA(1, 1, At, B1); G8_BAR;
+    }
+    {
+        G8_LDB(B0, 0, 0); G8_LDA(At, 0, 0); G8_STAGE(G8_SA(1, 1), A, m0 + HALF, nt - 1);
+        G8_BAR; G8_TIE_B(B0); G8_TIE_A(At); G8_MMA(0, 0, At, B0); G8_BAR;
+        G8_LDB(B1, 0, 1); G8_BAR; G8_TIE_B(B1); G8_MMA(0, 1, At, B1); G8_BAR;
+        G8_LDA(At, 0, 1); G8_WV(4); G8_BAR; G8_TIE_A(At); G8_MMA(1, 0, At, B0); G8_MMA(1, 1, At, B1); G8_BAR;
+    }
+    {
+        G8_LDB(B0, 1, 0); G8_LDA(At, 1, 0); G8_WV(2); G8_BAR; G8_TIE_B(B0); G8_TIE_A(At); G8_MMA(0, 0, At, B0); G8_BAR;
+        G8_LDB(B1, 1, 1); G8_WV(0); G8_BAR; G8_TIE_B(B1); G8_MMA(0, 1, At, B1); G8_BAR;
+        G8_LDA(At, 1, 1); G8_BAR; G8_TIE_A(At); G8_MMA(1, 0, At, B0); G8_MMA(1, 1, At, B1); G8_BAR;
+    }
+    if (wr == 0) G8_BAR;
+#undef G8_SA
+#undef G8_SB
+#undef G8_STAGE
+#undef G8_LDA
+#undef G8_LDB
+#undef G8_DSR
+#undef G8_TIE_A
+#undef G8_TIE_B
+#undef G8_MMA
+#undef G8_WV
+#undef G8_WL
+#undef G8_BAR
+#undef G8_SCHED
+
+    const int tid_e = opaque_tid(), wave_e = tid_e >> 6;
+    const int wr_e = wave_e >> 2, wc_e = wave_e & 3, fr_e = tid_e & 15, fq_e = (tid_e >> 4) & 3;
+    const int tok_w = m0 + wr_e * 64 + fr_e;
+    const int col_w = n0 + wc_e * 32 + 4 * fq_e;
     if (MODE == 1) {
 #pragma unroll
-        for (int ti = 0; ti < TI; ++ti) {
-            bf16_t* rowp = e.C + (size_t)(tokb + ti * 16) * 1024 + cb + 4 * q4;
-#pragma unroll
-            for (int fi = 0; fi < 4; ++fi) {
-                u32x2 o; o.x = pk_bf16(acc[fi][ti][0], acc[fi][ti][1]); o.y = pk_bf16(acc[fi][ti][2], acc[fi][ti][3]);
-                *(u32x2*)(rowp + fi * 16) = o;
+        for (int ai = 0; ai < 2; ++ai)
+#pragma unroll
+            for (int m = 0; m < 4; ++m) {
+                bf16_t* rowp = e.C + (size_t)(tok_w + ai * 128 + m * 16) * 1024 + col_w;
+#pragma unroll
+                for (int bj = 0; bj < 2; ++bj)
+#pragma unroll
+                    for (int n = 0; n < 2; ++n) {
+                        const f32x4 v = acc[ai][bj][m][n];
+                        u32x2 o; o.x = pk_bf16(v[0], v[1]); o.y = pk_bf16(v[2], v[3]);
+                        *(u32x2*)(rowp + bj * 128 + n * 16) = o;
+                    }
             }
-        }
     } else if (MODE == 2) {
-        if (cb < 256) {
-#pragma unroll
-            for (int ti = 0; ti < TI; ++ti) {
-                bf16_t* rowp = e.C + (size_t)(tokb + ti * 16) * 256 + cb + 4 * q4;
-#pragma unroll
-                for (int fi = 0; fi < 4; ++fi) {
-                    u32x2 o; o.x = pk_bf16(acc[fi][ti][0], acc[fi][ti][1]); o.y = pk_bf16(acc[fi][ti][2], acc[fi][ti][3]);
-                    *(u32x2*)(rowp + fi * 16) = o;
+        if (n0 == 0) {
+#pragma unroll
+            for (int ai = 0; ai < 2; ++ai)
+#pragma unroll
+                for (int m = 0; m < 4; ++m) {
+                    bf16_t* rowp = e.C + (size_t)(tok_w + ai * 128 + m * 16) * 256 + col_w;
+#pragma unroll
+                    for (int bj = 0; bj < 2; ++bj)
+#pragma unroll
+                        for (int n = 0; n < 2; ++n) {
+                            const f32x4 v = acc[ai][bj][m][n];
+                            u32x2 o; o.x = pk_bf16(v[0], v[1]); o.y = pk_bf16(v[2], v[3]);
+                            *(u32x2*)(rowp + bj * 128 + n * 16) = o;
+                        }
                 }
-            }
         } else {
-            const int hx = (cb - 256) >> 6;
-#pragma unroll
-            for (int ti = 0; ti < TI; ++ti) {
-                const int mt = tokb + ti * 16, b = mt >> 8, m = mt & 255;
-                bf16_t* bp = e.VT + ((size_t)(b * 4 + hx) * 64) * 256 + m;
-#pragma unroll
-                for (int fi = 0; fi < 4; ++fi)
-#pragma unroll
-                    for (int i = 0; i < 4; ++i) bp[(size_t)(fi * 16 + 4 * q4 + i) * 256] = (bf16_t)(pk_bf16(acc[fi][ti][i], 0.f) & 0xffffu);
-            }
+#pragma unroll
+            for (int ai = 0; ai < 2; ++ai)
+#pragma unroll
+                for (int m = 0; m < 4; ++m) {
+                    const int mt = tok_w + ai * 128 + m * 16, b = mt >> 8, mm = mt & 255;
+#pragma unroll
+                    for (int bj = 0; bj < 2; ++bj)
+#pragma unroll
+                        for (int n = 0; n < 2; ++n) {
+                            const int f = (col_w - 256) + bj * 128 + n * 16, hx = f >> 6, d = f & 63;
+                            bf16_t* bp = e.VT + ((size_t)(b * 4 + hx) * 64 + d) * 256 + mm;
+#pragma unroll
+                            for (int j = 0; j < 4; ++j) bp[(size_t)j * 256] = (bf16_t)(pk_bf16(acc[ai][bj][m][n][j], 0.f) & 0xffffu);
+                        }
+                }
         }
     } else {
-        if (cb >= 512 && cb < 1152) {
-            const bool isq = cb < 1024;
-            const float* gn = isq ? e.qn : e.kn;
-            const float osc = isq ? 0.125f * L2E : 1.0f;
-            f32x4 g[4];
-#pragma unroll
-            for (int fi = 0; fi < 4; ++fi) g[fi] = *(const f32x4*)(gn + fi * 16 + 4 * q4);
-#pragma unroll
-            for (int ti = 0; ti < TI; ++ti) {
-                const int tok = tokb + ti * 16;
-                float ss = 0.f;
-#pragma unroll
-                for (int fi = 0; fi < 4; ++fi)
-#pragma unroll
-                    for (int i = 0; i < 4; ++i) ss += acc[fi][ti][i] * acc[fi][ti][i];
-                ss += __shfl_xor(ss, 16); ss += __shfl_xor(ss, 32);
-                const float rinv = rsqrtf(ss * (1.0f / 64.0f) + EPS);
-                const int t = (tok < NPROMPT) ? (tok & 2047) : (tok & 4095);
-                const int rowi = t >> 6, coli = t & 63;
-                const f32x4* rt = (const f32x4*)(e.rope + (rowi * 16 + 4 * q4) * 2);
-                const f32x4* ct = (const f32x4*)(e.rope + (coli * 16 + 4 * q4) * 2);
-                const f32x4 r01 = rt[0], r23 = rt[1], c01 = ct[0], c23 = ct[1];
-                const float rc[4] = {r01[0], r01[2], r23[0], r23[2]}, rs[4] = {r01[1], r01[3], r23[1], r23[3]};
-                const float cc[4] = {c01[0], c01[2], c23[0], c23[2]}, cs[4] = {c01[1], c01[3], c23[1], c23[3]};
-                float o[4][4];
-#pragma unroll
-                for (int i = 0; i < 4; ++i) {
-                    const float a0 = acc[0][ti][i] * rinv * g[0][i], b0 = acc[1][ti][i] * rinv * g[1][i];
-                    const float a1 = acc[2][ti][i] * rinv * g[2][i], b1 = acc[3][ti][i] * rinv * g[3][i];
-                    o[0][i] = (a0 * rc[i] - b0 * rs[i]) * osc; o[1][i] = (b0 * rc[i] + a0 * rs[i]) * osc;
-                    o[2][i] = (a1 * cc[i] - b1 * cs[i]) * osc; o[3][i] = (b1 * cc[i] + a1 * cs[i]) * osc;
-                }
-                bf16_t* rowp = e.C + (size_t)tok * INW + cb + 4 * q4;
-#pragma unroll
-                for (int fi = 0; fi < 4; ++fi) {
-                    u32x2 w; w.x = pk_bf16(o[fi][0], o[fi][1]); w.y = pk_bf16(o[fi][2], o[fi][3]);
-                    *(u32x2*)(rowp + fi * 16) = w;
-                }
-            }
-        } else if (cb >= 1152 && cb < 1280) {
-            const int kvh = (cb - 1152) >> 6;
-#pragma unroll
-            for (int ti = 0; ti < TI; ++ti) {
-                const int tok = tokb + ti * 16;
-                bf16_t* bp; size_t T;
-                if (tok < NPROMPT) { const int b = tok >> 11, t = tok & 2047; T = 2048; bp = e.VT + ((size_t)(b * 2 + kvh) * 64) * 2048 + t; }
-                else { const int b = (tok - NPROMPT) >> 12, t = tok & 4095; T = 4096; bp = e.VT + (size_t)NPROMPT * 128 + ((size_t)(b * 2 + kvh) * 64) * 4096 + t; }
-#pragma unroll
-                for (int fi = 0; fi < 4; ++fi)
-#pragma unroll
-                    for (int i = 0; i < 4; ++i) bp[(size_t)(fi * 16 + 4 * q4 + i) * T] = (bf16_t)(pk_bf16(acc[fi][ti][i], 0.f) & 0xffffu);
-            }
-        } else {
-            const int kind = (cb < 256) ? 0 : ((cb >= 1792 && cb < 2048) ? 2 : 1);
-#pragma unroll
-            for (int ti = 0; ti < TI; ++ti) {
-                bf16_t* rowp = e.C + (size_t)(tokb + ti * 16) * INW + cb + 4 * q4;
-#pragma unroll
-                for (int fi = 0; fi < 4; ++fi) {
-                    float v[4];
-#pragma unroll
-                    for (int i = 0; i < 4; ++i) { const float x = acc[fi][ti][i]; v[i] = (kind == 0) ? x : ((kind == 2) ? x * (0.125f * L2E) : silu_f(x)); }
-                    u32x2 o; o.x = pk_bf16(v[0], v[1]); o.y = pk_bf16(v[2], v[3]);
-                    *(u32x2*)(rowp + fi * 16) = o;
-                }
+        const bool has_qk = (n0 >= 512 && n0 < 1152);
+        float* ssx = (float*)smem;
+        if (has_qk) {
+#pragma unroll
+            for (int ai = 0; ai < 2; ++ai)
+#pragma unroll
+                for (int bj = 0; bj < 2; ++bj)
+#pragma unroll
+                    for (int m = 0; m < 4; ++m) {
+                        float ss = 0.f;
+#pragma unroll
+                        for (int n = 0; n < 2; ++n)
+#pragma unroll
+                            for (int j = 0; j < 4; ++j) ss += acc[ai][bj][m][n][j] * acc[ai][bj][m][n][j];
+                        ss = x16_add(ss); ss = x32_add(ss);
+                        if (fq_e == 0) ssx[((wave_e * 2 + ai) * 2 + bj) * 64 + m * 16 + fr_e] = ss;
+                    }
+            __syncthreads();
+        }
+#pragma unroll
+        for (int bj = 0; bj < 2; ++bj) {
+            const int cb = n0 + bj * 128 + wc_e * 32;
+            const int c64 = cb & ~63;
+            if (c64 >= 512 && c64 < 1152) {
+                const bool isq = c64 < 1024;
+                const float* gn = (isq ? e.qn : e.kn) + (wc_e & 1) * 32 + 4 * fq_e;
+                const float osc = isq ? 0.125f * L2E : 1.0f;
+                const f32x4 g0 = *(const f32x4*)(gn), g1 = *(const f32x4*)(gn + 16);
+#pragma unroll
+                for (int ai = 0; ai < 2; ++ai)
+#pragma unroll
+                    for (int m = 0; m < 4; ++m) {
+                        const int tok = tok_w + ai * 128 + m * 16;
+                        const float ss = ssx[((wave_e * 2 + ai) * 2 + bj) * 64 + m * 16 + fr_e] + ssx[(((wave_e ^ 1) * 2 + ai) * 2 + bj) * 64 + m * 16 + fr_e];
+                        const float rinv = rsqrtf(ss * (1.0f / 64.0f) + EPS);
+                        const int t = (tok < NPROMPT) ? (tok & 2047) : (tok & 4095);
+                        const int ridx = (wc_e & 1) ? (t & 63) : (t >> 6);
+                        const f32x4* rt = (const f32x4*)(e.rope + (ridx * 16 + 4 * fq_e) * 2);
+                        const f32x4 r01 = rt[0], r23 = rt[1];
+                        const float rc[4] = {r01[0], r01[2], r23[0], r23[2]}, rs[4] = {r01[1], r01[3], r23[1], r23[3]};
+                        float oa[4], ob[4];
+#pragma unroll
+                        for (int j = 0; j < 4; ++j) {
+                            const float a = acc[ai][bj][m][0][j] * rinv * g0[j], b = acc[ai][bj][m][1][j] * rinv * g1[j];
+                            oa[j] = (a * rc[j] - b * rs[j]) * osc; ob[j] = (b * rc[j] + a * rs[j]) * osc;
+                        }
+                        bf16_t* rowp = e.C + (size_t)tok * INW + cb + 4 * fq_e;
+                        u32x2 w0, w1; w0.x = pk_bf16(oa[0], oa[1]); w0.y = pk_bf16(oa[2], oa[3]); w1.x = pk_bf16(ob[0], ob[1]); w1.y = pk_bf16(ob[2], ob[3]);
+                        *(u32x2*)(rowp) = w0; *(u32x2*)(rowp + 16) = w1;
+                    }
+            } else if (c64 >= 1152 && c64 < 1280) {
+#pragma unroll
+                for (int ai = 0; ai < 2; ++ai)
+#pragma unroll
+                    for (int m = 0; m < 4; ++m) {
+                        const int tok = tok_w + ai * 128 + m * 16;
+#pragma unroll
+                        for (int n = 0; n < 2; ++n) {
+                            const int f = cb + n * 16 + 4 * fq_e - 1152, kvh = f >> 6, d = f & 63;
+                            bf16_t* bp; size_t T;
+                            if (tok < NPROMPT) { const int b = tok >> 11, t = tok & 2047; T = 2048; bp = e.VT + ((size_t)(b * 2 + kvh) * 64 + d) * 2048 + t; }
+                            else { const int b = (tok - NPROMPT) >> 12, t = tok & 4095; T = 4096; bp = e.VT + (size_t)NPROMPT * 128 + ((size_t)(b * 2 + kvh) * 64 + d) * 4096 + t; }
+#pragma unroll
+                            for (int j = 0; j < 4; ++j) bp[(size_t)j * T] = (bf16_t)(pk_bf16(acc[ai][bj][m][n][j], 0.f) & 0xffffu);
+                        }
+                    }
+            } else {
+                const int kind = (c64 < 256) ? 0 : ((c64 >= 1792 && c64 < 2048) ? 2 : 1);
+#pragma unroll
+                for (int ai = 0; ai < 2; ++ai)
+#pragma unroll
+                    for (int m = 0; m < 4; ++m) {
+                        bf16_t* rowp = e.C + (size_t)(tok_w + ai * 128 + m * 16) * INW + cb + 4 * fq_e;
+#pragma unroll
+                        for (int n = 0; n < 2; ++n) {
+                            float v[4];
+#pragma unroll
+                            for (int j = 0; j < 4; ++j) { const float x = acc[ai][bj][m][n][j]; v[j] = (kind == 0) ? x : ((kind == 2) ? x * (0.125f * L2E) : silu_f(x)); }
+                            u32x2 o; o.x = pk_bf16(v[0], v[1]); o.y = pk_bf16(v[2], v[3]);
+                            *(u32x2*)(rowp + n * 16) = o;
+                        }
+                    }
             }
         }
     }
@@ -498,7 +576,7 @@
     }
 #undef A_LOAD
 #undef A_STORE
-    const float lt = lsum + __shfl_xor(lsum, 32);
+    const float lt = x32_add(lsum);
     const float inv = 1.0f / lt;
     bf16_t* op = O + (size_t)(wave * 32 + r) * 1024 + 4 * h;
 #pragma unroll
@@ -579,7 +657,7 @@
 #pragma unroll
         for (int kk2 = 0; kk2 < 4; ++kk2) { o0 = mfma32(VFRAG(kk2, 0), pf[kk2], o0); o1 = mfma32(VFRAG(kk2, 1), pf[kk2], o1); }
     }
-    const float lt = lsum + __shfl_xor(lsum, 32);
+    const float lt = x32_add(lsum);
     const float inv = 1.0f / lt;
     bf16_t* op = O + (size_t)(wave * 32 + r) * 1024 + 4 * h;
 #pragma unroll
@@ -817,7 +895,6 @@
     XcdBarrier xb = xcd_barrier_post((unsigned*)(p.ws + OFF_BAR), (volatile LAS unsigned*)&xb_words);
     if (p.phase_end > 1000) grid.sync();
     for (int ph = p.phase_begin; ph < p.phase_end; ++ph) {
-        const int tid = opaque_tid(), lane = tid & 63, wave = tid >> 6;
         unsigned char* ws = p.ws;
         bf16_t* H = (bf16_t*)(ws + OFF_H);
         bf16_t* Z = (bf16_t*)(ws + OFF_Z);
@@ -844,6 +921,7 @@
                 }
             }
             {
+                const int tid = opaque_tid(), lane = tid & 63, wave = tid >> 6;
                 constexpr int NR = NTOK + 2 * NMEMTOK;
                 auto desc = [&](int i, const float*& src, const float*& g, bf16_t*& dst) {
                     if (i < NTOK) { src = (i < NPROMPT) ? p.x_prompt + (size_t)i * DM : p.x_sample + (size_t)(i - NPROMPT) * DM; g = p.norm_pre; dst = H + (size_t)i * DM; }
@@ -863,7 +941,7 @@
                     }
                 }
             }
-            for (int i = bid * 512 + tid; i < 1024; i += nb * 512) rope_entry(i, ROPE);
+            { const int tid = opaque_tid(); for (int i = bid * 512 + tid; i < 1024; i += nb * 512) rope_entry(i, ROPE); }
         } else {
             const int l = (ph - 1) >> 2, sub = (ph - 1) & 3;
             if (sub == 0) {
@@ -883,9 +961,9 @@
                     }
                 }
             } else if (sub == 1) {
+                const int lane = opaque_tid() & 63;
                 float gq = fabsf(p.q_norm[l * 64 + lane]), gk = fabsf(p.k_norm[l * 64 + lane]);
-#pragma unroll
-                for (int o = 1; o < 64; o <<= 1) { gq = fmaxf(gq, __shfl_xor(gq, o)); gk = fmaxf(gk, __shfl_xor(gk, o)); }
+                gq = wave_max(gq); gk = wave_max(gk);
                 const float mfix = 8.0f * gq * gk * 1.02f * L2E;
                 const bool fixm = mfix < 28.0f;
                 for (int i = bid; i < 3072; i += nb) {
@@ -924,6 +1002,7 @@
                 const bool last = (l == DEPTH - 1);
                 auto xsrc = [&](int i) -> const float* {
                     return (l == 0) ? ((i < NPROMPT) ? p.x_prompt + (size_t)i * DM : p.x_sample + (size_t)(i - NPROMPT) * DM) : p.out + (size_t)i * DM; };
+                const int tid = opaque_tid(), lane = tid & 63, wave = tid >> 6;
                 int i = bid * 8 + wave;
                 if (i < NTOK) {
                     PostIn cur = post_row_load(xsrc(i), H + (size_t)i * DM, lane);
```

Result: faster. 1.731 ms (-2.7%).
